# Optimization experiments

Measured on AMD Instinct MI355X. Metric: run time of the kernel, lower is better.

## Reference

```python
"""One inference step of a conditioned hybrid decoder trunk (DEPTH layers), prompt and sample groups.

Each layer:
  adaLN-modulated RMSNorm -> ONE combined input projection whose columns are split between two
  parallel head groups reading the same normalised input:
    A) dilated sliding-window attention, 8 heads x 64, LongNet mixture of (window, dilation) =
       (128,1), (512,4), (2048,16); each branch attends to distances 0, d, 2d, ..., window
       (keys gathered by stride); branches merged per position and head with weights
       proportional to their softmax denominators; partial rotary on the first 16 of 64 dims.
    B) mLSTM matrix memory, 4 heads x 128, exponential input gate, sigmoid forget gate,
       running-max stabiliser, exact chunkwise-parallel form.
  -> per-group RMSNorm (Hymba-style scaled normalisation), concatenation, ONE output
  projection, adaLN-gated residual add;
  adaLN-modulated RMSNorm -> PEER product-key retrieval over 128^2 single-neuron experts,
  adaLN-gated residual add.
Final RMSNorm.

Inputs
  x_prompt (BATCH, SEQ, D_MODEL): positions 0..SEQ-1
  x_sample (DEC_BATCH, DEC_SEQ, D_MODEL): positions PAST_LEN..PAST_LEN+DEC_SEQ-1
  cache_k, cache_v (DEPTH, DEC_BATCH, WB, 8, 64), WB = min(2048, PAST_LEN): rotated keys and
      values of the last WB past positions, oldest first
  state_C (DEPTH, DEC_BATCH, 4, 128, 128), state_n (DEPTH, DEC_BATCH, 4, 128),
  state_m (DEPTH, DEC_BATCH, 4): stabilised mLSTM memory, normaliser and running max
  c_prompt (BATCH, D_MODEL), c_sample (DEC_BATCH, D_MODEL): conditioning vectors
Output tuple
  y_prompt (BATCH, SEQ, D_MODEL), y_sample (DEC_BATCH, DEC_SEQ, D_MODEL),
  k_prompt, v_prompt (DEPTH, BATCH, min(2048, SEQ), 8, 64)     last window rows of the prompt
  k_sample, v_sample (DEPTH, DEC_BATCH, DEC_SEQ, 8, 64)         new rows of the sample tokens
  C_prompt (DEPTH, BATCH, 4, 128, 128), n_prompt (DEPTH, BATCH, 4, 128), m_prompt (DEPTH, BATCH, 4)
  C_sample (DEPTH, DEC_BATCH, 4, 128, 128), n_sample (DEPTH, DEC_BATCH, 4, 128), m_sample (DEPTH, DEC_BATCH, 4)
"""
import functools
import jax
import jax.numpy as jnp
from jax import lax
import numpy as np

D_MODEL = 1024
BATCH = 1
SEQ = 16384
DEPTH = 1
DEC_BATCH = 128
DEC_SEQ = 8
PAST_LEN = 8192

ATT_HEAD_DIM = 64
ATT_WIDTH = D_MODEL // 2
ATT_HEADS = ATT_WIDTH // ATT_HEAD_DIM
ROT_DIM = ATT_HEAD_DIM // 4
ROPE_THETA = 500000.0
DILATED_BRANCHES = ((128, 1), (512, 4), (2048, 16))
WINDOW_MAX = 2048
ATT_BLOCK = 128
MLSTM_WIDTH = D_MODEL - ATT_WIDTH
MLSTM_HEADS = 4
MLSTM_HEAD_DIM = MLSTM_WIDTH // MLSTM_HEADS
MLSTM_CHUNK = 128
FORGET_BIAS = 3.0
MIX_WIDTH = ATT_WIDTH + MLSTM_WIDTH
IN_COLS = 3 * ATT_WIDTH + 4 * MLSTM_WIDTH + 2 * MLSTM_HEADS
PEER_HEADS = 8
PEER_NKEYS = 128
PEER_EXPERTS = PEER_NKEYS * PEER_NKEYS
PEER_QDIM = 256
PEER_HALF = PEER_QDIM // 2
PEER_TOPK = 16
PEER_BLOCK = 256
EPS = 1e-6


def rmsnorm(x, g):
    xf = x.astype(jnp.float32)
    y = xf * lax.rsqrt(jnp.mean(xf * xf, axis=-1, keepdims=True) + EPS)
    return (y * g.astype(jnp.float32)).astype(x.dtype)


def ada_modulation(c, w_ada, b_ada):
    mod = jax.nn.silu(c) @ w_ada + b_ada
    return [m[:, None, :] for m in jnp.split(mod, 6, axis=-1)]


def rope(x, pos):
    half = ROT_DIM // 2
    inv_freq = ROPE_THETA ** (-(jnp.arange(half, dtype=jnp.float32) * 2.0 / ROT_DIM))
    ang = pos.astype(jnp.float32)[:, None] * inv_freq[None, :]
    cos = jnp.cos(ang)[None, :, None, :]
    sin = jnp.sin(ang)[None, :, None, :]
    xr = x[..., :ROT_DIM].astype(jnp.float32)
    x1, x2 = xr[..., :half], xr[..., half:]
    rot = jnp.concatenate([x1 * cos - x2 * sin, x1 * sin + x2 * cos], axis=-1)
    return jnp.concatenate([rot.astype(x.dtype), x[..., ROT_DIM:]], axis=-1)


def dilated_branch_prompt(q, k, v, window, dil):
    B, S, H, Dh = q.shape
    nk = window // dil
    unit = dil * ATT_BLOCK
    Sp = -(-S // unit) * unit
    M = Sp // dil
    nb = M // ATT_BLOCK

    def split(a):
        a = jnp.pad(a, ((0, 0), (0, Sp - S), (0, 0), (0, 0)))
        a = a.reshape(B, M, dil, H, Dh).transpose(0, 2, 1, 3, 4)
        return a.reshape(B, dil, nb, ATT_BLOCK, H, Dh)

    def with_prev(a):
        prev = jnp.pad(a, ((0, 0), (0, 0), (1, 0), (0, 0), (0, 0), (0, 0)))[:, :, :-1]
        return jnp.concatenate([prev, a], axis=3)

    qb = split(q)
    kc = with_prev(split(k))
    vc = with_prev(split(v))
    s = jnp.einsum('brnqhd,brnkhd->brnhqk', qb, kc,
                   preferred_element_type=jnp.float32) * (ATT_HEAD_DIM ** -0.5)
    i = jnp.arange(ATT_BLOCK)[:, None]
    j = jnp.arange(2 * ATT_BLOCK)[None, :]
    dist = ATT_BLOCK + i - j
    blk = jnp.arange(nb)[:, None, None]
    valid = (dist >= 0) & (dist <= nk) & (blk * ATT_BLOCK + j - ATT_BLOCK >= 0)
    s = jnp.where(valid[None, None, :, None], s, -jnp.inf)
    m = jnp.max(s, axis=-1)
    p = jnp.exp(s - m[..., None])
    l = jnp.sum(p, axis=-1)
    o = jnp.einsum('brnhqk,brnkhd->brnqhd', p, vc.astype(jnp.float32))
    o = o / jnp.swapaxes(l, -1, -2)[..., None]
    lse = jnp.swapaxes(m + jnp.log(l), -1, -2)
    o = o.reshape(B, dil, M, H, Dh).transpose(0, 2, 1, 3, 4).reshape(B, Sp, H, Dh)[:, :S]
    lse = lse.reshape(B, dil, M, H).transpose(0, 2, 1, 3).reshape(B, Sp, H)[:, :S]
    return o, lse


def dilated_branch_sample(q, kall, vall, window, dil, wb):
    T = q.shape[1]
    nk = window // dil
    idx = wb + jnp.arange(T)[:, None] - dil * jnp.arange(nk + 1)[None, :]
    valid = idx >= 0
    idxc = jnp.clip(idx, 0)
    kg = kall[:, idxc]
    vg = vall[:, idxc]
    s = jnp.einsum('bthd,btjhd->bthj', q, kg,
                   preferred_element_type=jnp.float32) * (ATT_HEAD_DIM ** -0.5)
    s = jnp.where(valid[None, :, None, :], s, -jnp.inf)
    m = jnp.max(s, axis=-1)
    p = jnp.exp(s - m[..., None])
    l = jnp.sum(p, axis=-1)
    o = jnp.einsum('bthj,btjhd->bthd', p, vg.astype(jnp.float32)) / l[..., None]
    return o, m + jnp.log(l)


def combine_branches(outs, lses):
    w = jax.nn.softmax(jnp.stack(lses, axis=0), axis=0)
    return jnp.einsum('nbsh,nbshd->bshd', w, jnp.stack(outs, axis=0))


def att_prompt(q, k, v):
    outs, lses = [], []
    for window, dil in DILATED_BRANCHES:
        o, lse = dilated_branch_prompt(q, k, v, window, dil)
        outs.append(o)
        lses.append(lse)
    keep = min(WINDOW_MAX, q.shape[1])
    return combine_branches(outs, lses), (k[:, -keep:], v[:, -keep:])


def att_sample(q, k, v, k_buf, v_buf):
    wb = k_buf.shape[1]
    kall = jnp.concatenate([k_buf.astype(k.dtype), k], axis=1)
    vall = jnp.concatenate([v_buf.astype(v.dtype), v], axis=1)
    outs, lses = [], []
    for window, dil in DILATED_BRANCHES:
        o, lse = dilated_branch_sample(q, kall, vall, window, dil, wb)
        outs.append(o)
        lses.append(lse)
    return combine_branches(outs, lses), (k, v)


def mlstm_chunk(carry, inp):
    C, n, m = carry
    q, k, v, ig, lf = inp
    L = q.shape[2]
    F = jnp.cumsum(lf, axis=-1)
    causal = jnp.tril(jnp.ones((L, L), dtype=bool))
    logD = jnp.where(causal, F[..., :, None] - F[..., None, :] + ig[..., None, :], -jnp.inf)
    inter = F + m[..., None]
    m_t = jnp.maximum(jnp.max(logD, axis=-1), inter)
    Dm = jnp.exp(logD - m_t[..., None])
    a_inter = jnp.exp(inter - m_t)
    qk = jnp.einsum('bhtd,bhsd->bhts', q, k) * Dm
    num = jnp.einsum('bhts,bhsd->bhtd', qk, v) + a_inter[..., None] * jnp.einsum('bhvk,bhtk->bhtv', C, q)
    den = jnp.sum(qk, axis=-1) + a_inter * jnp.einsum('bhk,bhtk->bht', n, q)
    h = num / jnp.maximum(jnp.abs(den), jnp.exp(-m_t))[..., None]
    m_new = m_t[..., -1]
    w_s = jnp.exp(F[..., -1:] - F + ig - m_new[..., None])
    decay = jnp.exp(F[..., -1] + m - m_new)
    C_new = decay[..., None, None] * C + jnp.einsum('bhs,bhsv,bhsk->bhvk', w_s, v, k)
    n_new = decay[..., None] * n + jnp.einsum('bhs,bhsk->bhk', w_s, k)
    return (C_new, n_new, m_new), h


def mlstm_run(q, k, v, ig, lf, C0, n0, m0, chunk):
    B, S, H, Dh = q.shape
    nc = S // chunk

    def to_chunks(a):
        return a.reshape(B, nc, chunk, H, -1).transpose(1, 0, 3, 2, 4)

    xs = (to_chunks(q), to_chunks(k), to_chunks(v),
          to_chunks(ig[..., None])[..., 0], to_chunks(lf[..., None])[..., 0])
    (C, n, m), h = lax.scan(mlstm_chunk, (C0, n0, m0), xs)
    h = h.transpose(1, 0, 3, 2, 4).reshape(B, S, H, Dh)
    return h, (C, n, m)


def mlstm_prompt(q, k, v, ig, lf):
    B, S, H, Dh = q.shape
    C0 = jnp.zeros((B, H, Dh, Dh), jnp.float32)
    n0 = jnp.zeros((B, H, Dh), jnp.float32)
    m0 = jnp.zeros((B, H), jnp.float32)
    return mlstm_run(q, k, v, ig, lf, C0, n0, m0, min(MLSTM_CHUNK, S))


def mlstm_sample(q, k, v, ig, lf, C0, n0, m0):
    return mlstm_run(q, k, v, ig, lf, C0.astype(jnp.float32), n0.astype(jnp.float32),
                     m0.astype(jnp.float32), q.shape[1])


def peer_ffn(h, w_pq, keys_a, keys_b, peer_u, peer_v):
    T, D = h.shape
    Tp = -(-T // PEER_BLOCK) * PEER_BLOCK
    hp = jnp.pad(h, ((0, Tp - T), (0, 0))).reshape(Tp // PEER_BLOCK, PEER_BLOCK, D)

    def block(xb):
        q = (xb @ w_pq).reshape(PEER_BLOCK, PEER_HEADS, PEER_QDIM)
        sa = jnp.einsum('thd,hnd->thn', q[..., :PEER_HALF], keys_a, preferred_element_type=jnp.float32)
        sb = jnp.einsum('thd,hnd->thn', q[..., PEER_HALF:], keys_b, preferred_element_type=jnp.float32)
        va, ia = lax.top_k(sa, PEER_TOPK)
        vb, ib = lax.top_k(sb, PEER_TOPK)
        cand = (va[..., :, None] + vb[..., None, :]).reshape(PEER_BLOCK, PEER_HEADS, PEER_TOPK * PEER_TOPK)
        sc, ic = lax.top_k(cand, PEER_TOPK)
        ea = jnp.take_along_axis(ia, ic // PEER_TOPK, axis=-1)
        eb = jnp.take_along_axis(ib, ic % PEER_TOPK, axis=-1)
        e = ea * PEER_NKEYS + eb
        g = jax.nn.softmax(sc, axis=-1)
        act = jax.nn.gelu(jnp.einsum('thkd,td->thk', peer_u[e], xb,
                                     preferred_element_type=jnp.float32), approximate=False)
        coef = (g * act).astype(xb.dtype)
        return jnp.einsum('thk,thkd->td', coef, peer_v[e])

    return lax.map(block, hp).reshape(Tp, D)[:T]


def decoder_layer(x, c, pos, att_fn, mlstm_fn, w_ada, b_ada, g_mix, w_in, b_gates, g_grp,
                  w_out, g_ffn, w_pq, keys_a, keys_b, peer_u, peer_v):
    B, S, D = x.shape
    sh_a, sc_a, gt_a, sh_f, sc_f, gt_f = ada_modulation(c, w_ada, b_ada)
    h = rmsnorm(x, g_mix) * (1 + sc_a) + sh_a
    proj = h @ w_in
    A, M, H = ATT_WIDTH, MLSTM_WIDTH, MLSTM_HEADS
    cuts = [int(t) for t in np.cumsum([A, A, A, M, M, M, M, H])]
    aq, ak, av, mq, mk, mv, mo, mi, mf = jnp.split(proj, cuts, axis=-1)
    aq = rope(aq.reshape(B, S, ATT_HEADS, ATT_HEAD_DIM), pos)
    ak = rope(ak.reshape(B, S, ATT_HEADS, ATT_HEAD_DIM), pos)
    av = av.reshape(B, S, ATT_HEADS, ATT_HEAD_DIM)
    att, att_state = att_fn(aq, ak, av)
    f32 = jnp.float32
    ig = mi.astype(f32) + b_gates[:H].astype(f32)
    lf = jax.nn.log_sigmoid(mf.astype(f32) + b_gates[H:].astype(f32))
    mq = mq.reshape(B, S, H, MLSTM_HEAD_DIM).astype(f32)
    mk = mk.reshape(B, S, H, MLSTM_HEAD_DIM).astype(f32) * (MLSTM_HEAD_DIM ** -0.5)
    mv = mv.reshape(B, S, H, MLSTM_HEAD_DIM).astype(f32)
    hm, mlstm_state = mlstm_fn(mq, mk, mv, ig, lf)
    hm = hm.reshape(B, S, M) * jax.nn.sigmoid(mo.astype(f32))
    mixed = jnp.concatenate([rmsnorm(att.reshape(B, S, A).astype(x.dtype), g_grp[:A]),
                             rmsnorm(hm.astype(x.dtype), g_grp[A:])], axis=-1)
    x = x + gt_a * (mixed @ w_out)
    h2 = rmsnorm(x, g_ffn) * (1 + sc_f) + sh_f
    y = peer_ffn(h2.reshape(B * S, D), w_pq, keys_a, keys_b, peer_u, peer_v).reshape(B, S, D)
    x = x + gt_f * y
    return x, att_state, mlstm_state


def setup_inputs(seed: int = 0) -> dict:
    key = jax.random.key(seed)
    ks = jax.random.split(key, 24)
    f32 = jnp.float32
    D = D_MODEL
    wb = min(WINDOW_MAX, PAST_LEN)

    def nrm(k, shape, s):
        return jax.random.normal(k, shape, f32) * s

    b_gates = jnp.concatenate([nrm(ks[12], (DEPTH, MLSTM_HEADS), 0.1),
                               FORGET_BIAS + nrm(ks[13], (DEPTH, MLSTM_HEADS), 0.1)], axis=-1)
    return {
        'x_prompt': nrm(ks[0], (BATCH, SEQ, D), 1.0),
        'x_sample': nrm(ks[1], (DEC_BATCH, DEC_SEQ, D), 1.0),
        'cache_k': nrm(ks[2], (DEPTH, DEC_BATCH, wb, ATT_HEADS, ATT_HEAD_DIM), 1.0),
        'cache_v': nrm(ks[3], (DEPTH, DEC_BATCH, wb, ATT_HEADS, ATT_HEAD_DIM), 1.0),
        'state_C': nrm(ks[4], (DEPTH, DEC_BATCH, MLSTM_HEADS, MLSTM_HEAD_DIM, MLSTM_HEAD_DIM), 0.1),
        'state_n': nrm(ks[5], (DEPTH, DEC_BATCH, MLSTM_HEADS, MLSTM_HEAD_DIM), 0.3),
        'state_m': jax.random.uniform(ks[6], (DEPTH, DEC_BATCH, MLSTM_HEADS), f32, 1.0, 3.0),
        'c_prompt': nrm(ks[7], (BATCH, D), 1.0),
        'c_sample': nrm(ks[8], (DEC_BATCH, D), 1.0),
        'w_ada': nrm(ks[9], (DEPTH, D, 6 * D), 0.5 * D ** -0.5),
        'b_ada': nrm(ks[10], (DEPTH, 6 * D), 0.1),
        'g_mix': 1.0 + nrm(ks[11], (DEPTH, D), 0.05),
        'w_in': nrm(ks[14], (DEPTH, D, IN_COLS), D ** -0.5),
        'b_gates': b_gates,
        'g_grp': 1.0 + nrm(ks[15], (DEPTH, MIX_WIDTH), 0.05),
        'w_out': nrm(ks[16], (DEPTH, MIX_WIDTH, D), MIX_WIDTH ** -0.5),
        'g_ffn': 1.0 + nrm(ks[17], (DEPTH, D), 0.05),
        'w_pq': nrm(ks[18], (DEPTH, D, PEER_HEADS * PEER_QDIM), D ** -0.5),
        'peer_keys_a': nrm(ks[19], (DEPTH, PEER_HEADS, PEER_NKEYS, PEER_HALF), PEER_HALF ** -0.5),
        'peer_keys_b': nrm(ks[20], (DEPTH, PEER_HEADS, PEER_NKEYS, PEER_HALF), PEER_HALF ** -0.5),
        'peer_u': nrm(ks[21], (DEPTH, PEER_EXPERTS, D), D ** -0.5),
        'peer_v': nrm(ks[22], (DEPTH, PEER_EXPERTS, D), (PEER_HEADS * PEER_TOPK) ** -0.5),
        'g_final': 1.0 + nrm(ks[23], (D,), 0.05),
    }


def reference(x_prompt, x_sample, cache_k, cache_v, state_C, state_n, state_m, c_prompt, c_sample,
              w_ada, b_ada, g_mix, w_in, b_gates, g_grp, w_out, g_ffn, w_pq,
              peer_keys_a, peer_keys_b, peer_u, peer_v, g_final):
    S = x_prompt.shape[1]
    T = x_sample.shape[1]
    pos_p = jnp.arange(S, dtype=jnp.int32)
    pos_s = PAST_LEN + jnp.arange(T, dtype=jnp.int32)
    xp, xs = x_prompt, x_sample
    kp, vp, ksm, vsm, Cp, nP, mP, Cs, nS, mS = [], [], [], [], [], [], [], [], [], []
    for l in range(DEPTH):
        w = (w_ada[l], b_ada[l], g_mix[l], w_in[l], b_gates[l], g_grp[l], w_out[l], g_ffn[l],
             w_pq[l], peer_keys_a[l], peer_keys_b[l], peer_u[l], peer_v[l])
        xp, (k1, v1), (C1, n1, m1) = decoder_layer(xp, c_prompt, pos_p, att_prompt, mlstm_prompt, *w)
        att_s = functools.partial(att_sample, k_buf=cache_k[l], v_buf=cache_v[l])
        mlstm_s = functools.partial(mlstm_sample, C0=state_C[l], n0=state_n[l], m0=state_m[l])
        xs, (k2, v2), (C2, n2, m2) = decoder_layer(xs, c_sample, pos_s, att_s, mlstm_s, *w)
        kp.append(k1); vp.append(v1); Cp.append(C1); nP.append(n1); mP.append(m1)
        ksm.append(k2); vsm.append(v2); Cs.append(C2); nS.append(n2); mS.append(m2)
    y_prompt = rmsnorm(xp, g_final)
    y_sample = rmsnorm(xs, g_final)
    return (y_prompt, y_sample, jnp.stack(kp), jnp.stack(vp), jnp.stack(ksm), jnp.stack(vsm),
            jnp.stack(Cp), jnp.stack(nP), jnp.stack(mP), jnp.stack(Cs), jnp.stack(nS), jnp.stack(mS))
```

## Files before the change

### kernel.hip

```cpp
#include <hip/hip_runtime.h>
#include <cstdio>
#include <cstdint>
#include <cmath>
#ifndef MK_ONE_LAUNCH
#define MK_ONE_LAUNCH 1
#endif
#define LAS __attribute__((address_space(3)))
#define GAS __attribute__((address_space(1)))
typedef unsigned short bf16;
typedef short bf16x8 __attribute__((ext_vector_type(8)));
typedef float f32x4 __attribute__((ext_vector_type(4)));
typedef float f32x2 __attribute__((ext_vector_type(2)));
typedef unsigned u32x4 __attribute__((ext_vector_type(4)));
typedef unsigned u32x2 __attribute__((ext_vector_type(2)));

constexpr int NP = 16384, NSMP = 1024, MT = NP + NSMP, DM = 1024;
constexpr int NWAVES = 8, NTHREADS = 512, NPH = 11;
constexpr int P1W = 2560;
constexpr int C_AQ = 0, C_AK = 512, C_MQ = 1024, C_MO = 1536, C_MK = 2048;
constexpr int R_MVT = 0, R_AVT = 512;
constexpr size_t MiB = 1u << 20;
constexpr size_t WS_CTL = 0, CTL_ZERO_BYTES = 1 * MiB;
constexpr size_t WS_MOD = 1 * MiB, WS_ROPE = 5 * MiB, WS_IG = 7 * MiB, WS_LF = 8 * MiB, WS_BS = 9 * MiB, WS_CMB = 10 * MiB, WS_CH = 11 * MiB;
constexpr size_t WS_WIN = 12 * MiB, WS_WOUT = 20 * MiB, WS_WPQ = 22 * MiB, WS_KEYS = 26 * MiB, WS_U = 27 * MiB, WS_V = 59 * MiB;
constexpr size_t WS_H = 91 * MiB, WS_P1 = 125 * MiB, WS_PT = 210 * MiB, WS_VT4 = 261 * MiB, WS_VT16 = 277 * MiB, WS_ATT = 293 * MiB, WS_HMS = 310 * MiB;
constexpr size_t WS_MIX = 312 * MiB, WS_X1 = 346 * MiB, WS_QP = 414 * MiB, WS_DC = 482 * MiB, WS_DN = 514 * MiB, WS_CPREV = 515 * MiB, WS_NPREV = 531 * MiB, WS_SELE = 532 * MiB, WS_SELG = 541 * MiB, WS_HM = 550 * MiB, WS_SSA = 567 * MiB, WS_SSM = 568 * MiB, WS_END = 569 * MiB;
constexpr size_t O_YP = 0, O_YS = 16777216, O_KP = 17825792, O_VP = 18874368, O_KS = 19922944, O_VS = 20447232, O_CP = 20971520, O_NP = 21037056, O_MP = 21037568,
                 O_CS = 21037572, O_NS = 29426180, O_MS = 29491716, O_END = 29492228;
constexpr int CW_BAR = 4096;
constexpr int RING_BYTES = 131072, LDS_BYTES = 147456, LDSCTL_OFF = LDS_BYTES - 1024;
constexpr float EPS = 1e-6f;

struct Args { const float* in[23]; float* out; unsigned char* ws; int ph_lo, ph_hi; };

__device__ __forceinline__ unsigned f2bf(float f) { unsigned u = __builtin_bit_cast(unsigned, f); return (u + 0x7fffu + ((u >> 16) & 1u)) >> 16; }
__device__ __forceinline__ unsigned pk2(float lo, float hi) { return f2bf(lo) | (f2bf(hi) << 16); }
__device__ __forceinline__ float bf_lo(unsigned w) { return __uint_as_float(w << 16); }
__device__ __forceinline__ float bf_hi(unsigned w) { return __uint_as_float(w & 0xffff0000u); }
__device__ __forceinline__ float wave_sum(float v) {
#pragma unroll
    for (int o = 1; o < 64; o <<= 1) v += __shfl_xor(v, o);
    return v;
}
__device__ __forceinline__ f32x4 mfma16(bf16x8 a, bf16x8 b, f32x4 c) { return __builtin_amdgcn_mfma_f32_16x16x32_bf16(a, b, c, 0, 0, 0); }
__device__ __forceinline__ bf16x8 ldfrag(const bf16* p) { return *(const bf16x8*)p; }
__device__ __forceinline__ bf16x8 pack8(f32x4 a, f32x4 b) { u32x4 w; w.x = pk2(a[0], a[1]); w.y = pk2(a[2], a[3]); w.z = pk2(b[0], b[1]); w.w = pk2(b[2], b[3]); return __builtin_bit_cast(bf16x8, w); }
__device__ __forceinline__ float sigmoidf_(float x) { return __builtin_amdgcn_rcpf(1.f + __expf(-x)); }
#define LDS_WAIT() asm volatile("s_waitcnt lgkmcnt(0)" ::: "memory")
namespace pg8 {
#define PG8_LAS __attribute__((address_space(3)))
typedef unsigned short bf16_t;
typedef short bf16x8 __attribute__((ext_vector_type(8)));
typedef float f32x4 __attribute__((ext_vector_type(4)));
typedef unsigned u32x4 __attribute__((ext_vector_type(4)));
constexpr int BM = 256, BK = 64, HALF = 128, HTB = HALF * BK * 2  , STAGE_BYTES = 8 * HTB, NXCD = 8, WGM = 8;

__host__ __device__ __forceinline__ int lds_byte(int r, int c) { const int st = (r >> 4) * 2 + (c >> 5), rr = r & 15, cc = c & 31, ob = rr * 64 + cc * 2; return st * 1024 + (ob ^ (((ob >> 9) & 1) << 5)); }
__host__ __device__ __forceinline__ void stage_rc(int b, int& R, int& C) { const int st = b / 1024, sb = b % 1024, swz = sb ^ (((sb >> 9) & 1) << 5); R = (st >> 1) * 16 + swz / 64; C = (st & 1) * 32 + (swz % 64) / 2; }
__host__ __device__ __forceinline__ int perm32(int rho) { const int n = rho >> 4, i = rho & 15; return 8 * (i >> 2) + 4 * n + (i & 3); }

struct Unit { int pm, pn, half; };
struct Gemm { const bf16_t* A; const bf16_t* Bt; int M, N, K; const bf16_t* A2; const bf16_t* Bt2; };

struct StaticOrder {
    int nM, nN, nwg, G, c;
    __host__ __device__ void init(int M, int N, int G_, int c_) { nM = M / BM; nN = N / BM; nwg = nM * nN; G = G_; c = c_; }
    __host__ __device__ bool next(int i, Unit& u) const {
        const long L = (long)i * G + c; if (L >= nwg) return false;
        int wgid = (int)L; { const int q = nwg / NXCD, r = nwg % NXCD, xcd = wgid % NXCD, off = wgid / NXCD; wgid = (xcd < r ? xcd * (q + 1) : r * (q + 1) + (xcd - r) * q) + off; }
        const int nig = WGM * nN, gid = wgid / nig, fm = gid * WGM, gsz = (nM - fm) < WGM ? (nM - fm) : WGM;
        u.pm = fm + ((wgid % nig) % gsz); u.pn = (wgid % nig) / gsz; return true;
    }
    __device__ __forceinline__ void a_ready(const Unit&) const {}
    __device__ __forceinline__ void done(const Unit&) const {}
};
struct PairOrder {
    StaticOrder S;
    __host__ __device__ bool next(int i, Unit& u) const { if (!S.next(i >> 1, u)) return false; u.half = i & 1; return true; }
    __device__ __forceinline__ void a_ready(const Unit&) const {}
    __device__ __forceinline__ void done(const Unit&) const {}
};

__device__ __forceinline__ unsigned cvt_pk_bf16(float lo, float hi) { unsigned r; asm volatile("v_cvt_pk_bf16_f32 %0, %1, %2" : "=v"(r) : "v"(lo), "v"(hi)); return r; }
typedef float f32x2 __attribute__((ext_vector_type(2)));
__device__ __forceinline__ f32x2 gelu_pk(f32x2 v) {
    const f32x2 av = __builtin_elementwise_abs(v), d = av * 0.2316418882f + 1.0f;
    f32x2 t; t.x = __builtin_amdgcn_rcpf(d.x); t.y = __builtin_amdgcn_rcpf(d.y);
    f32x2 q = t * 0.5307027145f + (-0.7265760135f); q = q * t + 0.7107068705f; q = q * t + (-0.142248368f); q = q * t + 0.127414796f; q = q * t;
    const f32x2 s = (v * v) * (-0.72134752044f);
    f32x2 e; e.x = __builtin_amdgcn_exp2f(s.x); e.y = __builtin_amdgcn_exp2f(s.y);
    const f32x2 m = v * (q * e), r = v - m;
    f32x2 o; o.x = v.x < 0.f ? m.x : r.x; o.y = v.y < 0.f ? m.y : r.y; return o;
}

template <int ACT  > struct EpiBf16 {
    static constexpr bool PERM = true, AFTER_DRAIN = false, PAIR = false; static_assert(ACT == 0 || ACT == 1, "EpiBf16: ACT is 0 (none) or 1 (gelu_pk)");
    bf16_t* O; int ldc; const float* bias; int split_cols; size_t split_stride; float scale0;
    __device__ __forceinline__ void operator()(const f32x4 (&acc)[2][2][4][2], const Unit& u, int wr, int wc, int fr, int fq) const {
        const int row0 = u.pm * BM + wr * 64 + fr; int colt = u.pn * BM; bf16_t* base = O;
        float sc = 1.f; if (split_cols) { const int t = colt / split_cols; base += (size_t)t * split_stride; colt -= t * split_cols; if (t == 0) sc = scale0; }
        const int col0 = colt + wc * 32 + 8 * fq, bcol0 = u.pn * BM + wc * 32 + 8 * fq;
        f32x4 bv[2][2];
#pragma unroll
        for (int bj = 0; bj < 2; ++bj)
#pragma unroll
            for (int n = 0; n < 2; ++n) bv[bj][n] = bias ? *(const f32x4*)(bias + bcol0 + bj * HALF + 4 * n) : (f32x4){0.f, 0.f, 0.f, 0.f};
#pragma unroll
        for (int ai = 0; ai < 2; ++ai)
#pragma unroll
            for (int m = 0; m < 4; ++m) { bf16_t* rowp = base + (size_t)(row0 + ai * HALF + m * 16) * ldc + col0;
#pragma unroll
                for (int bj = 0; bj < 2; ++bj) { f32x4 v0 = acc[ai][bj][m][0] + bv[bj][0], v1 = acc[ai][bj][m][1] + bv[bj][1];
                    if (ACT == 1) { f32x2 a = gelu_pk((f32x2){v0[0], v0[1]}), b = gelu_pk((f32x2){v0[2], v0[3]}), c = gelu_pk((f32x2){v1[0], v1[1]}), d = gelu_pk((f32x2){v1[2], v1[3]});
                        v0 = (f32x4){a.x, a.y, b.x, b.y}; v1 = (f32x4){c.x, c.y, d.x, d.y}; }
                    v0 = v0 * sc; v1 = v1 * sc; u32x4 w; w.x = cvt_pk_bf16(v0[0], v0[1]); w.y = cvt_pk_bf16(v0[2], v0[3]); w.z = cvt_pk_bf16(v1[0], v1[1]); w.w = cvt_pk_bf16(v1[2], v1[3]);
                    *(u32x4*)(rowp + bj * HALF) = w; } }
    }
};
template <class Epi, class Sched, bool ALIGN_EPI = false, bool SP2 = false>
__device__ __forceinline__ void gemm_phase(PG8_LAS unsigned char* lds, const Gemm g, const Sched& S, const Epi& E) {
    const int tid = threadIdx.x, wid = __builtin_amdgcn_readfirstlane(tid >> 6), lane = tid & 63, wr = wid >> 2, wc = wid & 3, fr = lane & 15, fq = lane >> 4;
    const int K = g.K, nt = K / BK;
    unsigned voffA[2], voffB[2];
#pragma unroll
    for (int i = 0; i < 2; ++i) { int R, C; stage_rc(tid * 16 + i * 8192, R, C); const int Rb = Epi::PERM ? ((R & ~31) + perm32(R & 31)) : R;
        voffA[i] = (unsigned)(R * K + C) * 2u; voffB[i] = (unsigned)(Rb * K + C) * 2u; }
    const size_t kstep = (size_t)(BK * 2);
    const size_t hstep = (size_t)HALF * K * 2;
    const size_t tstep = 2 * hstep;
    const unsigned ldsw = (unsigned)wid * 1024u;
    const int aoff = lds_byte(wr * 64 + fr, fq * 8), boff = lds_byte(wc * 32 + fr, fq * 8);
#define PG8_SA(b, h) (((b) * 2 + (h)) * HTB)
#define PG8_SB(b, h) ((4 + (b) * 2 + (h)) * HTB)
#define PG8_STAGE(bufoff, gbase, voff) do { _Pragma("unroll") for (int _i = 0; _i < 2; ++_i) \
        __builtin_amdgcn_global_load_lds((const unsigned*)((const char*)(gbase) + (voff)[_i]), (PG8_LAS unsigned*)(lds + (bufoff) + ldsw + _i * 8192), 16, 0, 0); } while (0)
#define PG8_LDA(dst, b, h) do { _Pragma("unroll") for (int m = 0; m < 4; ++m) _Pragma("unroll") for (int k = 0; k < 2; ++k) dst[m][k] = *(const PG8_LAS bf16x8*)(lds + PG8_SA(b, h) + aoff + m * 2048 + k * 1024); } while (0)
#define PG8_LDB(dst, b, h) do { _Pragma("unroll") for (int n = 0; n < 2; ++n) _Pragma("unroll") for (int k = 0; k < 2; ++k) dst[n][k] = *(const PG8_LAS bf16x8*)(lds + PG8_SB(b, h) + boff + n * 2048 + k * 1024); } while (0)
#define PG8_MMA(ai, bj, At, Bt) do { __builtin_amdgcn_s_setprio(1); _Pragma("unroll") for (int m = 0; m < 4; ++m) _Pragma("unroll") for (int n = 0; n < 2; ++n) _Pragma("unroll") for (int k = 0; k < 2; ++k) \
        acc[ai][bj][m][n] = __builtin_amdgcn_mfma_f32_16x16x32_bf16(Bt[n][k], At[m][k], acc[ai][bj][m][n], 0, 0, 0); __builtin_amdgcn_s_setprio(0); } while (0)
#define PG8_WAIT_V(n) asm volatile("s_waitcnt vmcnt(" #n ")" ::: "memory")
#define PG8_WAIT_L(n) asm volatile("s_waitcnt lgkmcnt(" #n ")" ::: "memory")
#define PG8_BAR __builtin_amdgcn_s_barrier()
#define PG8_SCHED __builtin_amdgcn_sched_barrier(0)
    Unit cur, nxt; int ui = 0;
    if (!S.next(0, cur)) return;
    f32x4 acc[2][2][4][2];
#pragma unroll
    for (int a = 0; a < 2; ++a)
#pragma unroll
        for (int b = 0; b < 2; ++b)
#pragma unroll
            for (int m = 0; m < 4; ++m)
#pragma unroll
                for (int n = 0; n < 2; ++n) acc[a][b][m][n] = (f32x4){0.f, 0.f, 0.f, 0.f};
    bf16x8 At[4][2], B0[2][2], B1[2][2];
    const char* cA; const char* cB;
    if constexpr (Epi::PAIR) { cA = (const char*)(cur.half ? g.A2 : g.A) + (size_t)cur.pm * tstep; cB = (const char*)(cur.half ? g.Bt2 : g.Bt) + (size_t)cur.pn * tstep; }
    else { cA = (const char*)g.A + (size_t)cur.pm * tstep; cB = (const char*)g.Bt + (size_t)cur.pn * tstep; }
    S.a_ready(cur);
    if constexpr (SP2) {
        PG8_STAGE(PG8_SB(0, 0), cB, voffB); PG8_STAGE(PG8_SB(0, 1), cB + hstep, voffB); PG8_STAGE(PG8_SA(0, 0), cA, voffA); PG8_STAGE(PG8_SA(0, 1), cA + hstep, voffA);
        if (wr == 1) PG8_BAR;
        PG8_WAIT_V(2); PG8_BAR;
        PG8_STAGE(PG8_SB(1, 0), cB + kstep, voffB); PG8_STAGE(PG8_SA(1, 0), cA + kstep, voffA); PG8_STAGE(PG8_SB(1, 1), cB + hstep + kstep, voffB);
        PG8_WAIT_V(6); PG8_BAR;
    } else {
        PG8_STAGE(PG8_SB(0, 0), cB, voffB); PG8_STAGE(PG8_SA(0, 0), cA, voffA); PG8_STAGE(PG8_SB(0, 1), cB + hstep, voffB); PG8_STAGE(PG8_SA(0, 1), cA + hstep, voffA);
        if (wr == 1) PG8_BAR;
        PG8_WAIT_V(4); PG8_BAR;
        PG8_STAGE(PG8_SB(1, 0), cB + kstep, voffB); PG8_STAGE(PG8_SA(1, 0), cA + kstep, voffA); PG8_STAGE(PG8_SB(1, 1), cB + hstep + kstep, voffB);
        PG8_WAIT_V(6); PG8_BAR;
    }
    for (;;) {
        const bool has_next = S.next(ui + 1, nxt);
        const char* nA; const char* nB;
        if constexpr (Epi::PAIR) { nA = has_next ? (const char*)(nxt.half ? g.A2 : g.A) + (size_t)nxt.pm * tstep : cA; nB = has_next ? (const char*)(nxt.half ? g.Bt2 : g.Bt) + (size_t)nxt.pn * tstep : cB; }
        else { nA = has_next ? (const char*)g.A + (size_t)nxt.pm * tstep : cA; nB = has_next ? (const char*)g.Bt + (size_t)nxt.pn * tstep : cB; }
        for (int t = 0; t < nt; t += 2) {
            const bool last = (t == nt - 2);
            const char* a1 = cA + (size_t)(t + 1) * kstep;
            const char* a2 = last ? nA : cA + (size_t)(t + 2) * kstep; const char* b2 = last ? nB : cB + (size_t)(t + 2) * kstep;
            const char* a3 = a2 + kstep; const char* b3 = b2 + kstep;
            if (last && has_next) S.a_ready(nxt);
            if constexpr (SP2) {
            PG8_LDB(B0, 0, 0); PG8_LDB(B1, 0, 1); PG8_SCHED; PG8_LDA(At, 0, 0); PG8_STAGE(PG8_SA(1, 1), a1 + hstep, voffA);
            PG8_WAIT_V(8); PG8_WAIT_L(0); PG8_BAR; PG8_MMA(0, 0, At, B0); PG8_MMA(0, 1, At, B1); PG8_BAR; PG8_SCHED;
            PG8_LDA(At, 0, 1); PG8_STAGE(PG8_SB(0, 0), b2, voffB); PG8_STAGE(PG8_SB(0, 1), b2 + hstep, voffB); PG8_STAGE(PG8_SA(0, 0), a2, voffA);
            PG8_WAIT_V(8); PG8_WAIT_L(0); PG8_BAR; PG8_MMA(1, 0, At, B0); PG8_MMA(1, 1, At, B1); PG8_BAR; PG8_SCHED;
            PG8_LDB(B0, 1, 0); PG8_LDB(B1, 1, 1); PG8_SCHED; PG8_LDA(At, 1, 0); PG8_STAGE(PG8_SA(0, 1), a2 + hstep, voffA);
            PG8_WAIT_V(8); PG8_WAIT_L(0); PG8_BAR; PG8_MMA(0, 0, At, B0); PG8_MMA(0, 1, At, B1); PG8_BAR; PG8_SCHED;
            PG8_LDA(At, 1, 1); PG8_STAGE(PG8_SB(1, 0), b3, voffB); PG8_STAGE(PG8_SB(1, 1), b3 + hstep, voffB); PG8_STAGE(PG8_SA(1, 0), a3, voffA);
            PG8_WAIT_V(8); PG8_WAIT_L(0); PG8_BAR; PG8_MMA(1, 0, At, B0); PG8_MMA(1, 1, At, B1); PG8_BAR; PG8_SCHED;
            } else {
            PG8_LDB(B0, 0, 0); PG8_SCHED; PG8_LDA(At, 0, 0); PG8_STAGE(PG8_SA(1, 1), a1 + hstep, voffA);
            PG8_WAIT_L(8); PG8_BAR; PG8_WAIT_L(0); PG8_MMA(0, 0, At, B0); PG8_BAR; PG8_SCHED;
            PG8_LDB(B1, 0, 1); PG8_STAGE(PG8_SB(0, 0), b2, voffB);
            PG8_BAR; PG8_WAIT_L(0); PG8_MMA(0, 1, At, B1); PG8_BAR;
            PG8_LDA(At, 0, 1); PG8_STAGE(PG8_SA(0, 0), a2, voffA);
            PG8_BAR; PG8_WAIT_L(0); PG8_MMA(1, 0, At, B0); PG8_BAR; PG8_SCHED;
            PG8_STAGE(PG8_SB(0, 1), b2 + hstep, voffB);
            PG8_WAIT_V(6); PG8_BAR; PG8_MMA(1, 1, At, B1); PG8_BAR;
            PG8_LDB(B0, 1, 0); PG8_SCHED; PG8_LDA(At, 1, 0); PG8_STAGE(PG8_SA(0, 1), a2 + hstep, voffA);
            PG8_WAIT_L(8); PG8_BAR; PG8_WAIT_L(0); PG8_MMA(0, 0, At, B0); PG8_BAR; PG8_SCHED;
            PG8_LDB(B1, 1, 1); PG8_STAGE(PG8_SB(1, 0), b3, voffB);
            PG8_BAR; PG8_WAIT_L(0); PG8_MMA(0, 1, At, B1); PG8_BAR;
            PG8_LDA(At, 1, 1); PG8_STAGE(PG8_SA(1, 0), a3, voffA);
            PG8_BAR; PG8_WAIT_L(0); PG8_MMA(1, 0, At, B0); PG8_BAR; PG8_SCHED;
            PG8_STAGE(PG8_SB(1, 1), b3 + hstep, voffB);
            PG8_WAIT_V(6); PG8_BAR; PG8_MMA(1, 1, At, B1); PG8_BAR;
            }
        }
        if constexpr (ALIGN_EPI) { if (wr == 0) PG8_BAR; }
        if constexpr (Epi::PAIR) { if (cur.half == 0) E.mid(acc, cur, wr, wc, fr, fq); else E(acc, cur, wr, wc, fr, fq); }
        else if constexpr (!Epi::AFTER_DRAIN) { E(acc, cur, wr, wc, fr, fq); S.done(cur); }
        if (!has_next) break;
        if (!(Epi::PAIR && cur.half == 0))
#pragma unroll
        for (int a = 0; a < 2; ++a)
#pragma unroll
            for (int b = 0; b < 2; ++b)
#pragma unroll
                for (int m = 0; m < 4; ++m)
#pragma unroll
                    for (int n = 0; n < 2; ++n) acc[a][b][m][n] = (f32x4){0.f, 0.f, 0.f, 0.f};
        cur = nxt; cA = nA; cB = nB; ++ui;
        if constexpr (ALIGN_EPI) { if (wr == 1) PG8_BAR; }
    }
    PG8_WAIT_V(0);
    if constexpr (!ALIGN_EPI) { if (wr == 0) PG8_BAR; }
    PG8_BAR;
    if constexpr (Epi::AFTER_DRAIN) { E.fused(acc, cur, wr, wc, fr, fq, lds, wid, lane); S.done(cur); }
#undef PG8_SA
#undef PG8_SB
#undef PG8_STAGE
#undef PG8_LDA
#undef PG8_LDB
#undef PG8_MMA
#undef PG8_WAIT_V
#undef PG8_WAIT_L
#undef PG8_BAR
#undef PG8_SCHED
}
}
typedef GAS unsigned gu32;
#define RLX_AGENT __ATOMIC_RELAXED, __HIP_MEMORY_SCOPE_AGENT
#define XB_TMO      128
#define XB_XCNT(j)  (256  + 64 * (j))
#define XB_XSUB(j)  (1280 + 64 * (j))
#define XB_XGEN(j)  (2304 + 64 * (j))
#define XB_TOP      3328
#define XB_TOPGEN   3392
#define XCD_BAR_WORDS 3456
#define XB_SPIN_CAP (1u << 18)

__device__ __forceinline__ unsigned xb_ld(unsigned* p)              { return __hip_atomic_load(p, __ATOMIC_RELAXED, __HIP_MEMORY_SCOPE_AGENT); }
__device__ __forceinline__ unsigned xb_add(unsigned* p, unsigned v) { return __hip_atomic_fetch_add(p, v, __ATOMIC_RELAXED, __HIP_MEMORY_SCOPE_AGENT); }
__device__ __forceinline__ unsigned xb_xcc_id() { return (unsigned)__builtin_amdgcn_s_getreg((3 << 11) | 20) & 0xFu; }
#define XB_SPIN(cond, bar) do { unsigned _sp = 0; while (cond) { __builtin_amdgcn_s_sleep(1); \
    if ((++_sp & 255u) == 0u) { if (xb_ld(&(bar)[XB_TMO])) break; if (_sp > XB_SPIN_CAP) { atomicAdd(&(bar)[XB_TMO], 1u); break; } } } } while (0)

struct XcdBarrier {
    unsigned* bar; unsigned x;
    volatile LAS unsigned* st;
};

__device__ __forceinline__ XcdBarrier xcd_barrier_post(unsigned* bar, volatile LAS unsigned* st) {
    XcdBarrier b; b.bar = bar; b.x = xb_xcc_id(); b.st = st;
    if (threadIdx.x == 0) (void)xb_add(&bar[XB_XCNT(b.x)], 1u);
    return b;
}
__device__ __forceinline__ void xcd_barrier_complete(unsigned* bar, unsigned x, unsigned& nloc, unsigned& nx) {
    const unsigned G = gridDim.x * gridDim.y * gridDim.z;
    unsigned sum, cnt, mine, sp = 0u;
    for (;;) {
        sum = 0u; cnt = 0u; mine = 0u;
#pragma unroll
        for (unsigned j = 0; j < 16; ++j) { const unsigned c = xb_ld(&bar[XB_XCNT(j)]); sum += c; cnt += (c > 0u) ? 1u : 0u; mine = (j == x) ? c : mine; }
        if (sum == G) break;
        __builtin_amdgcn_s_sleep(1);
        if ((++sp & 255u) == 0u) { if (xb_ld(&bar[XB_TMO])) break; if (sp > XB_SPIN_CAP) { atomicAdd(&bar[XB_TMO], 1u); break; } }
    }
    nloc = mine > 0u ? mine : 1u; nx = cnt > 0u ? cnt : 1u;
}

__device__ __forceinline__ void xcd_barrier(const XcdBarrier& b) {
    asm volatile("s_waitcnt vmcnt(0)" ::: "memory");
    __syncthreads();
    if (threadIdx.x == 0) {
        unsigned* bar = b.bar;
        __builtin_amdgcn_s_waitcnt(0);
        unsigned nloc = b.st[0], nx = b.st[1];
        if (nloc == 0u) { xcd_barrier_complete(bar, b.x, nloc, nx); b.st[0] = nloc; b.st[1] = nx; }
        const unsigned old = xb_add(&bar[XB_XSUB(b.x)], 1u);
        const unsigned gen = old / nloc;
        if (old + 1u == (gen + 1u) * nloc) {
            __builtin_amdgcn_fence(__ATOMIC_RELEASE, "agent");
            asm volatile("s_waitcnt vmcnt(0)" ::: "memory");
            const unsigned og = xb_add(&bar[XB_TOP], 1u);
            const unsigned tg = og / nx;
            if (og + 1u == (tg + 1u) * nx) xb_add(&bar[XB_TOPGEN], 1u);
            else XB_SPIN(xb_ld(&bar[XB_TOPGEN]) == tg, bar);
            __builtin_amdgcn_fence(__ATOMIC_ACQUIRE, "agent");
            xb_add(&bar[XB_XGEN(b.x)], 1u);
            asm volatile("s_waitcnt vmcnt(0)" ::: "memory");
        } else {
            XB_SPIN(xb_ld(&bar[XB_XGEN(b.x)]) == gen, bar);
            __builtin_amdgcn_fence(__ATOMIC_ACQUIRE, "agent");
            asm volatile("s_waitcnt vmcnt(0)" ::: "memory");
        }
    }
    __syncthreads();
}
struct EpiStd {
    static constexpr bool PERM = true, AFTER_DRAIN = false, PAIR = false;
    bf16* P1; const float* rope; float* kp; float* ks;
    __device__ __forceinline__ void operator()(const pg8::f32x4 (&acc)[2][2][4][2], const pg8::Unit& u, int wr, int wc, int fr, int fq) const {
        const int blk = u.pn >> 1;
        const bool do_rope = (blk <= 1) && ((wc & 1) == 0);
        const float scale = blk == 0 ? 0.125f : (blk == 4 ? 0.08838834764831845f : 1.f);
        const int row0 = u.pm * 256 + wr * 64 + fr, colw = u.pn * 256 + wc * 32 + 8 * fq;
#pragma unroll
        for (int ai = 0; ai < 2; ++ai)
#pragma unroll
            for (int m = 0; m < 4; ++m) {
                const int r = row0 + ai * 128 + m * 16;
                f32x4 cs0 = {1.f, 1.f, 1.f, 1.f}, cs1 = cs0, sn0 = {0.f, 0.f, 0.f, 0.f}, sn1 = sn0;
                if (do_rope) { const int pi = r < NP ? r : NP + ((r - NP) & 7); const f32x4* rp = (const f32x4*)(rope + (size_t)pi * 16); cs0 = rp[0]; cs1 = rp[1]; sn0 = rp[2]; sn1 = rp[3]; }
#pragma unroll
                for (int bj = 0; bj < 2; ++bj) {
                    f32x4 v0 = acc[ai][bj][m][0], v1 = acc[ai][bj][m][1];
                    if (do_rope) {
                        f32x4 p0, p1;
#pragma unroll
                        for (int e = 0; e < 4; ++e) { p0[e] = __shfl_xor(v0[e], 16); p1[e] = __shfl_xor(v1[e], 16); }
                        if (fq == 0) { v0 = v0 * cs0 - p0 * sn0; v1 = v1 * cs1 - p1 * sn1; }
                        else if (fq == 1) { v0 = p0 * sn0 + v0 * cs0; v1 = p1 * sn1 + v1 * cs1; }
                    }
                    v0 = v0 * scale; v1 = v1 * scale;
                    u32x4 w; w.x = pg8::cvt_pk_bf16(v0[0], v0[1]); w.y = pg8::cvt_pk_bf16(v0[2], v0[3]); w.z = pg8::cvt_pk_bf16(v1[0], v1[1]); w.w = pg8::cvt_pk_bf16(v1[2], v1[3]);
                    *(u32x4*)(P1 + (size_t)r * P1W + colw + bj * 128) = w;
                    if (blk == 1 && r >= NP - 2048) {
                        const int col = colw + bj * 128 - C_AK;
                        float* dst = (r < NP ? kp + (size_t)(r - (NP - 2048)) * 512 : ks + (size_t)(r - NP) * 512) + col;
                        *(f32x4*)dst = v0; *(f32x4*)(dst + 4) = v1;
                    }
                }
            }
    }
};
struct EpiTr {
    static constexpr bool PERM = true, AFTER_DRAIN = false, PAIR = false;
    bf16* PT; float* vp; float* vs;
    __device__ __forceinline__ void operator()(const pg8::f32x4 (&acc)[2][2][4][2], const pg8::Unit& u, int wr, int wc, int fr, int fq) const {
        const int blk = u.pm >> 1;
        const int f0 = u.pm * 256 + wr * 64 + fr, tok0 = u.pn * 256 + wc * 32 + 8 * fq;
        const bool vout = (blk == 1) && (u.pn >= (NP - 2048) / 256);
#pragma unroll
        for (int ai = 0; ai < 2; ++ai)
#pragma unroll
            for (int m = 0; m < 4; ++m) {
                const int f = f0 + ai * 128 + m * 16;
#pragma unroll
                for (int bj = 0; bj < 2; ++bj) {
                    const int tk = tok0 + bj * 128;
                    const f32x4 v0 = acc[ai][bj][m][0], v1 = acc[ai][bj][m][1];
                    u32x4 w; w.x = pg8::cvt_pk_bf16(v0[0], v0[1]); w.y = pg8::cvt_pk_bf16(v0[2], v0[3]); w.z = pg8::cvt_pk_bf16(v1[0], v1[1]); w.w = pg8::cvt_pk_bf16(v1[2], v1[3]);
                    *(u32x4*)(PT + (size_t)f * MT + tk) = w;
                    if (vout) {
                        const int vf = f - R_AVT;
                        float* dst = (tk < NP ? vp + (size_t)(tk - (NP - 2048)) * 512 : vs + (size_t)(tk - NP) * 512) + vf;
#pragma unroll
                        for (int e = 0; e < 4; ++e) { dst[(size_t)e * 512] = v0[e]; dst[(size_t)(e + 4) * 512] = v1[e]; }
                    }
                }
            }
    }
};
struct EpiX1P {
    static constexpr bool PERM = true, AFTER_DRAIN = false, PAIR = true;
    const float* xp; const float* xs; const float* mod; const float* SSA; const float* SSM; float* x1;
    __device__ __forceinline__ void mid(pg8::f32x4 (&acc)[2][2][4][2], const pg8::Unit& u, int wr, int wc, int fr, int fq) const {
        const int row0 = u.pm * 256 + wr * 64 + fr;
#pragma unroll
        for (int ai = 0; ai < 2; ++ai)
#pragma unroll
            for (int m = 0; m < 4; ++m) {
                const int r = row0 + ai * 128 + m * 16;
                const f32x4 a0 = *(const f32x4*)(SSA + (size_t)r * 8), a1 = *(const f32x4*)(SSA + (size_t)r * 8 + 4), m0 = *(const f32x4*)(SSM + (size_t)r * 4);
                const float ssa = ((a0[0] + a0[1]) + (a0[2] + a0[3])) + ((a1[0] + a1[1]) + (a1[2] + a1[3])), ssm = (m0[0] + m0[1]) + (m0[2] + m0[3]);
                const float ratio = __builtin_amdgcn_rsqf(ssa * (1.f / 512.f) + EPS) * __builtin_amdgcn_sqrtf(ssm * (1.f / 512.f) + EPS);
#pragma unroll
                for (int bj = 0; bj < 2; ++bj) { acc[ai][bj][m][0] = acc[ai][bj][m][0] * ratio; acc[ai][bj][m][1] = acc[ai][bj][m][1] * ratio; }
            }
    }
    __device__ __forceinline__ void operator()(const pg8::f32x4 (&acc)[2][2][4][2], const pg8::Unit& u, int wr, int wc, int fr, int fq) const {
        const int row0 = u.pm * 256 + wr * 64 + fr, colw = u.pn * 256 + wc * 32 + 8 * fq;
#pragma unroll
        for (int ai = 0; ai < 2; ++ai)
#pragma unroll
            for (int m = 0; m < 4; ++m) {
                const int r = row0 + ai * 128 + m * 16;
                const int brow = r < NP ? 0 : 1 + ((r - NP) >> 3);
                const float* gt = mod + (size_t)brow * 6144 + 2048;
                const f32x4 s4 = *(const f32x4*)(SSM + (size_t)r * 4);
                const float ss = (s4[0] + s4[1]) + (s4[2] + s4[3]);
                const float rstd = 1.0f / sqrtf(ss * (1.f / 512.f) + EPS);
                const float* base = r < NP ? xp + (size_t)r * DM : xs + (size_t)(r - NP) * DM;
#pragma unroll
                for (int bj = 0; bj < 2; ++bj) {
                    const int col = colw + bj * 128;
                    const f32x4 x0 = *(const f32x4*)(base + col), x1v = *(const f32x4*)(base + col + 4), g0 = *(const f32x4*)(gt + col) * rstd, g1 = *(const f32x4*)(gt + col + 4) * rstd;
                    *(f32x4*)(x1 + (size_t)r * DM + col) = x0 + g0 * acc[ai][bj][m][0];
                    *(f32x4*)(x1 + (size_t)r * DM + col + 4) = x1v + g1 * acc[ai][bj][m][1];
                }
            }
    }
};
__device__ __forceinline__ void p0_transpose_item(const float* W, int ldw, int col0, int K, bf16* WT, int row_off, const float* kscale, LAS float* scr, int item, int nblk, int lane) {
    const int kb = item / nblk, nb = item % nblk, k0 = 64 * kb, n0 = 32 * nb;
    float tv[32];
#pragma unroll
    for (int i = 0; i < 32; ++i) { const int kk = 2 * i + (lane >> 5); tv[i] = W[(size_t)(k0 + kk) * ldw + col0 + n0 + (lane & 31)]; }
#pragma unroll
    for (int i = 0; i < 32; ++i) { const int kk = 2 * i + (lane >> 5); float v = tv[i]; if (kscale) v *= kscale[k0 + kk]; scr[kk * 33 + (lane & 31)] = v; }
    LDS_WAIT(); asm volatile("" ::: "memory");
    const int c = lane & 7;
#pragma unroll
    for (int j = 0; j < 4; ++j) { const int n = (lane >> 3) + 8 * j; const LAS float* s = scr + (8 * c) * 33 + n;
        u32x4 o; o.x = pk2(s[0 * 33], s[1 * 33]); o.y = pk2(s[2 * 33], s[3 * 33]); o.z = pk2(s[4 * 33], s[5 * 33]); o.w = pk2(s[6 * 33], s[7 * 33]);
        *(u32x4*)(WT + (size_t)(row_off + n0 + n) * K + k0 + 8 * c) = o; }
    LDS_WAIT(); asm volatile("" ::: "memory");
}
__device__ __forceinline__ void cvt512h(const float* src, bf16* dst, int lane) {
    const f32x4 a = *(const f32x4*)(src + 8 * lane), b = *(const f32x4*)(src + 8 * lane + 4);
    typedef _Float16 hv2 __attribute__((ext_vector_type(2)));
    u32x4 w; hv2 t;
    t[0] = (_Float16)a[0]; t[1] = (_Float16)a[1]; w.x = __builtin_bit_cast(unsigned, t); t[0] = (_Float16)a[2]; t[1] = (_Float16)a[3]; w.y = __builtin_bit_cast(unsigned, t);
    t[0] = (_Float16)b[0]; t[1] = (_Float16)b[1]; w.z = __builtin_bit_cast(unsigned, t); t[0] = (_Float16)b[2]; t[1] = (_Float16)b[3]; w.w = __builtin_bit_cast(unsigned, t);
    *(u32x4*)(dst + 8 * lane) = w;
}
__device__ __forceinline__ void cvt512(const float* src, bf16* dst, int lane) {
    const f32x4 a = *(const f32x4*)(src + 8 * lane), b = *(const f32x4*)(src + 8 * lane + 4);
    u32x4 w; w.x = pk2(a[0], a[1]); w.y = pk2(a[2], a[3]); w.z = pk2(b[0], b[1]); w.w = pk2(b[2], b[3]);
    *(u32x4*)(dst + 8 * lane) = w;
}
__device__ __forceinline__ void prep_weights_late(const Args& a, LAS unsigned char* lds, int wave, int lane, int widx, int nwork) {
    unsigned char* ws = a.ws;
    LAS float* scr = (LAS float*)(lds + wave * 16384);
    bf16* WoutT = (bf16*)(ws + WS_WOUT); bf16* WpqT = (bf16*)(ws + WS_WPQ); bf16* KEYS = (bf16*)(ws + WS_KEYS);
    for (int it = widx; it < 512 + 1024 + 512; it += nwork) {
        int r = it;
        if (r < 512) { const int hf = r >> 8;
            p0_transpose_item(a.in[15] + (size_t)hf * 512 * 1024, 1024, 0, 512, WoutT + (size_t)hf * 1024 * 512, 0, a.in[14] + hf * 512, scr, r & 255, 32, lane); continue; }
        r -= 512;
        if (r < 1024) { p0_transpose_item(a.in[17], 2048, 0, DM, WpqT, 0, nullptr, scr, r, 64, lane); continue; }
        r -= 1024;
        const int side = r >= 256 ? 1 : 0; if (side) r -= 256;
        const int h = r >> 5, rem = r & 31;
        cvt512(a.in[18 + side] + (size_t)h * 16384 + rem * 512, KEYS + (size_t)(h * 2 + side) * 16384 + rem * 512, lane);
    }
}
__device__ __forceinline__ void prep_tables(const Args& a, int lane, int widx, int nwork, int it_lo, int it_hi) {
    unsigned char* ws = a.ws;
    float* SCU = (float*)(ws + WS_CH) + 65536; float* SCV = (float*)(ws + WS_CH) + 131072;
    for (int it = it_lo + widx; it < it_hi; it += nwork) {
        const int tb = it >= 4096 ? 1 : 0; const int row0 = 4 * (it - tb * 4096);
        const float* src = a.in[20 + tb] + (size_t)row0 * DM + 16 * lane; unsigned char* dst = (unsigned char*)(ws + (tb ? WS_V : WS_U)) + (size_t)row0 * DM + 16 * lane;
        f32x4 v[4][4];
#pragma unroll
        for (int r = 0; r < 4; ++r)
#pragma unroll
            for (int q = 0; q < 4; ++q) v[r][q] = *(const f32x4*)(src + (size_t)r * DM + 4 * q);
#pragma unroll
        for (int r = 0; r < 4; ++r) {
            float am = 0.f;
#pragma unroll
            for (int q = 0; q < 4; ++q) am = fmaxf(fmaxf(am, fmaxf(fabsf(v[r][q][0]), fabsf(v[r][q][1]))), fmaxf(fabsf(v[r][q][2]), fabsf(v[r][q][3])));
#pragma unroll
            for (int o = 1; o < 64; o <<= 1) am = fmaxf(am, __shfl_xor(am, o));
            const float inv = am > 0.f ? 127.f / am : 0.f;
            u32x4 w;
#pragma unroll
            for (int q = 0; q < 4; ++q) { unsigned pk = 0;
#pragma unroll
                for (int e = 0; e < 4; ++e) pk |= ((unsigned)(int)rintf(v[r][q][e] * inv) & 0xffu) << (8 * e);
                w[q] = pk; }
            *(u32x4*)(dst + (size_t)r * DM) = w;
            if (lane == 0) (tb ? SCV : SCU)[row0 + r] = am * (1.f / 127.f);
        }
    }
}
__device__ __forceinline__ void phase0(const Args& a, LAS unsigned char* lds, int tid, int wave, int lane, int vcu, int G, int pmask) {
    unsigned char* ws = a.ws;
    float* mod = (float*)(ws + WS_MOD);
    {
        const float* cp = a.in[7]; const float* cs = a.in[8]; const float* wada = a.in[9]; const float* bada = a.in[10];
        LAS float* scr = (LAS float*)(lds + wave * 8704);
        LAS float* RED = (LAS float*)(lds + 81920);
        const int i16 = lane & 15, g = lane >> 4;
        for (int u = vcu; u < ((pmask & 1) ? 192 : 0); u += G) {
            const int n0 = 32 * u;
            f32x4 acc[2][9];
#pragma unroll
            for (int nt = 0; nt < 2; ++nt)
#pragma unroll
                for (int bt = 0; bt < 9; ++bt) acc[nt][bt] = (f32x4){0.f, 0.f, 0.f, 0.f};
#pragma unroll 1
            for (int ch = 0; ch < 2; ++ch) {
                const int k0 = 128 * wave + 64 * ch;
#pragma unroll 8
                for (int i = 0; i < 32; ++i) { const int kk = 2 * i + (lane >> 5); scr[kk * 33 + (lane & 31)] = wada[(size_t)(k0 + kk) * 6144 + n0 + (lane & 31)]; }
                LDS_WAIT(); asm volatile("" ::: "memory");
#pragma unroll
                for (int ks = 0; ks < 2; ++ks) {
                    bf16x8 ah[2], al[2];
#pragma unroll
                    for (int nt = 0; nt < 2; ++nt) { float v[8]; unsigned hb[8], lb[8];
#pragma unroll
                        for (int j = 0; j < 8; ++j) { v[j] = scr[(32 * ks + 8 * g + j) * 33 + 16 * nt + i16]; hb[j] = f2bf(v[j]); lb[j] = f2bf(v[j] - __uint_as_float(hb[j] << 16)); }
                        u32x4 wh, wl; wh.x = hb[0] | (hb[1] << 16); wh.y = hb[2] | (hb[3] << 16); wh.z = hb[4] | (hb[5] << 16); wh.w = hb[6] | (hb[7] << 16);
                        wl.x = lb[0] | (lb[1] << 16); wl.y = lb[2] | (lb[3] << 16); wl.z = lb[4] | (lb[5] << 16); wl.w = lb[6] | (lb[7] << 16);
                        ah[nt] = __builtin_bit_cast(bf16x8, wh); al[nt] = __builtin_bit_cast(bf16x8, wl); }
#pragma unroll
                    for (int bt = 0; bt < 9; ++bt) {
                        const int b = 16 * bt + i16; const int k = k0 + 32 * ks + 8 * g;
                        f32x4 c0 = {0.f, 0.f, 0.f, 0.f}, c1 = c0;
                        if (b < 129) { const float* cr = b == 0 ? cp + k : cs + (size_t)(b - 1) * DM + k; c0 = *(const f32x4*)cr; c1 = *(const f32x4*)(cr + 4); }
                        unsigned hb[8], lb[8];
#pragma unroll
                        for (int j = 0; j < 8; ++j) { const float c = j < 4 ? c0[j & 3] : c1[j & 3]; const float sv = c * __builtin_amdgcn_rcpf(1.f + __expf(-c)); hb[j] = f2bf(sv); lb[j] = f2bf(sv - __uint_as_float(hb[j] << 16)); }
                        u32x4 wh, wl; wh.x = hb[0] | (hb[1] << 16); wh.y = hb[2] | (hb[3] << 16); wh.z = hb[4] | (hb[5] << 16); wh.w = hb[6] | (hb[7] << 16);
                        wl.x = lb[0] | (lb[1] << 16); wl.y = lb[2] | (lb[3] << 16); wl.z = lb[4] | (lb[5] << 16); wl.w = lb[6] | (lb[7] << 16);
                        const bf16x8 bh = __builtin_bit_cast(bf16x8, wh), bl = __builtin_bit_cast(bf16x8, wl);
#pragma unroll
                        for (int nt = 0; nt < 2; ++nt) { acc[nt][bt] = mfma16(ah[nt], bh, acc[nt][bt]); acc[nt][bt] = mfma16(ah[nt], bl, acc[nt][bt]); acc[nt][bt] = mfma16(al[nt], bh, acc[nt][bt]); }
                    }
                }
                LDS_WAIT(); asm volatile("" ::: "memory");
            }
            __syncthreads();
            for (int r = 0; r < 2; ++r) {
                if ((wave >> 2) == r) {
                    LAS float* RG = (LAS float*)lds + (wave & 3) * (32 * 145);
#pragma unroll
                    for (int nt = 0; nt < 2; ++nt)
#pragma unroll
                        for (int bt = 0; bt < 9; ++bt)
#pragma unroll
                            for (int e = 0; e < 4; ++e) { LAS float* pp = RG + (16 * nt + 4 * g + e) * 145 + 16 * bt + i16; *pp = (r == 0 ? 0.f : *pp) + acc[nt][bt][e]; }
                }
                __syncthreads();
            }
            { const int n = tid & 31, bg = tid >> 5; const float bb = bada[n0 + n];
#pragma unroll
              for (int i = 0; i < 9; ++i) { const int b = bg * 9 + i; const LAS float* r0 = (const LAS float*)lds + n * 145 + b;
                  if (b < 129) mod[(size_t)b * 6144 + n0 + n] = ((r0[0] + r0[32 * 145]) + (r0[2 * 32 * 145] + r0[3 * 32 * 145])) + bb; } }
            __syncthreads();
        }
        __syncthreads();
    }
    const int gw = vcu * NWAVES + wave, NGW = G * NWAVES;
    {
        LAS float* scr = (LAS float*)(lds + wave * 16384);
        bf16* WinT = (bf16*)(ws + WS_WIN);
        for (int r = gw; r < ((pmask & 2) ? 7 * 256 : 0); r += NGW) {
            const int blk = r >> 8; const int src_col = blk == 0 ? 0 : blk == 1 ? 512 : blk == 2 ? 1536 : blk == 3 ? 3072 : blk == 4 ? 2048 : blk == 5 ? 2560 : 1024;
            p0_transpose_item(a.in[12], 3592, src_col, DM, WinT, 512 * blk, nullptr, scr, r & 255, 16, lane);
        }
    }
    float* rope = (float*)(ws + WS_ROPE);
    for (int i = vcu * NTHREADS + tid; i < ((pmask & 8) ? (NP + 8) * 8 : 0); i += G * NTHREADS) {
        const int pi = i >> 3, f = i & 7; const double pos = pi < NP ? (double)pi : (double)(8192 + (pi - NP));
        const double invf = f == 0 ? 1.0 : f == 1 ? 0.19392274474868576 : f == 2 ? 0.03760603093086393 : f == 3 ? 0.007292664737217109 : f == 4 ? 0.001414213562373095
                          : f == 5 ? 0.0002742481756762073 : f == 6 ? 5.318295896944988e-05 : 1.031338537721246e-05;
        const double ang = pos * invf;
        rope[(size_t)pi * 16 + f] = (float)cos(ang); rope[(size_t)pi * 16 + 8 + f] = (float)sin(ang);
    }
}
template <bool FIRST>
__device__ __forceinline__ void phase_norm(const Args& a, LAS unsigned char* lds, int tid, int wave, int lane, int vcu, int G) {
    unsigned char* ws = a.ws;
    const float* mod = (const float*)(ws + WS_MOD);
    const float* gvec = a.in[FIRST ? 11 : 16];
    bf16* H = (bf16*)(ws + WS_H);
    LAS float* WG = (LAS float*)lds;
    if (FIRST) {
        for (int i = tid; i < DM * 8; i += NTHREADS) WG[(i & 7) * DM + (i >> 3)] = a.in[12][(size_t)(i >> 3) * 3592 + 3584 + (i & 7)];
        __syncthreads();
    }
    const int sh_off = FIRST ? 0 : 3072, sc_off = FIRST ? 1024 : 4096;
    const int gw = vcu * NWAVES + wave, NGW = G * NWAVES;
    const int nit = G == 256 ? 5 : (MT + 2 * NGW - 1) / (2 * NGW);
    for (int it = 0; it < nit; ++it) {
        int rr[2];
#pragma unroll
        for (int k = 0; k < 2; ++k) { const int slot = 2 * it + k;
            rr[k] = G == 256 ? ((slot < 8 || (slot == 8 && wave < 4)) ? 68 * vcu + (slot < 8 ? wave + 8 * slot : 64 + wave) : MT) : gw + slot * NGW; }
        f32x4 vv[2][4];
#pragma unroll
        for (int k = 0; k < 2; ++k) { const int r = rr[k]; if (r < MT) {
            const float* xrow = FIRST ? (r < NP ? a.in[0] + (size_t)r * DM : a.in[1] + (size_t)(r - NP) * DM) : (const float*)(ws + WS_X1) + (size_t)r * DM;
#pragma unroll
            for (int j = 0; j < 4; ++j) vv[k][j] = *(const f32x4*)(xrow + 4 * lane + 256 * j); } }
#pragma unroll
        for (int k = 0; k < 2; ++k) { const int r = rr[k]; if (r < MT) {
        const int brow = r < NP ? 0 : 1 + ((r - NP) >> 3);
        const float* mrow = mod + (size_t)brow * 6144;
        float ss = 0.f;
#pragma unroll
        for (int j = 0; j < 4; ++j) ss += (vv[k][j][0] * vv[k][j][0] + vv[k][j][1] * vv[k][j][1]) + (vv[k][j][2] * vv[k][j][2] + vv[k][j][3] * vv[k][j][3]);
        const float rstd = 1.0f / sqrtf(wave_sum(ss) * (1.f / DM) + EPS);
        float gp[8];
#pragma unroll
        for (int e = 0; e < 8; ++e) gp[e] = 0.f;
#pragma unroll
        for (int j = 0; j < 4; ++j) {
            const int c = 4 * lane + 256 * j;
            const f32x4 g = *(const f32x4*)(gvec + c), sc = *(const f32x4*)(mrow + sc_off + c), sh = *(const f32x4*)(mrow + sh_off + c);
            f32x4 h = (vv[k][j] * rstd) * g * (sc + 1.0f) + sh;
            u32x2 w; w.x = pk2(h[0], h[1]); w.y = pk2(h[2], h[3]);
            *(u32x2*)(H + (size_t)r * DM + c) = w;
            if (FIRST) {
#pragma unroll
                for (int e = 0; e < 8; ++e) { const f32x4 w4 = *(const LAS f32x4*)(WG + e * DM + c); gp[e] += (h[0] * w4[0] + h[1] * w4[1]) + (h[2] * w4[2] + h[3] * w4[3]); }
            }
        }
        if (FIRST) {
#pragma unroll
            for (int e = 0; e < 8; ++e) gp[e] = wave_sum(gp[e]);
            if (lane < 4) { const float bi = a.in[13][lane], bf = a.in[13][4 + lane];
                float ig = 0.f, fg = 0.f;
#pragma unroll
                for (int e = 0; e < 4; ++e) { if (lane == e) { ig = gp[e]; fg = gp[4 + e]; } }
                ig += bi; fg += bf;
                const float lf = fminf(fg, 0.f) - log1pf(__expf(-fabsf(fg)));
                ((float*)(ws + WS_IG))[(size_t)r * 4 + lane] = ig; ((float*)(ws + WS_LF))[(size_t)r * 4 + lane] = lf; }
        }
        } }
    }
}
__device__ __forceinline__ float bfv(bf16 v) { return __uint_as_float((unsigned)v << 16); }
template <int MASK> __device__ __forceinline__ void phase3(const Args& a, LAS unsigned char* lds, int tid, int wave, int lane, int vcu, int G) {
    unsigned char* ws = a.ws;
    const bf16* P1 = (const bf16*)(ws + WS_P1); const bf16* PT = (const bf16*)(ws + WS_PT);
    const float* IG = (const float*)(ws + WS_IG); const float* LF = (const float*)(ws + WS_LF);
    const int i16 = lane & 15, g = lane >> 4;
    const int gw = vcu * NWAVES + wave, NGW = G * NWAVES;
    if (MASK & 1) {
        bf16* ATT = (bf16*)(ws + WS_ATT);
        LAS float* ST = (LAS float*)lds;
        struct SState { float m, l; f32x4 o; };
#define SA_UPD(S, sc, mult, v4) do { const float mn_ = fmaxf((S).m, (sc)); const float fo_ = __expf((S).m - mn_), pn_ = (mult) * __expf((sc) - mn_); \
            (S).l = (S).l * fo_ + pn_; (S).o = (S).o * fo_ + (v4) * pn_; (S).m = mn_; } while (0)
#define SA_DOT(qv, kv4, out) do { float d_ = ((qv)[0] * (kv4)[0] + (qv)[1] * (kv4)[1]) + ((qv)[2] * (kv4)[2] + (qv)[3] * (kv4)[3]); \
            d_ += __builtin_bit_cast(float, __builtin_amdgcn_update_dpp(0, __builtin_bit_cast(int, d_), 0xB1, 0xF, 0xF, true)); \
            d_ += __builtin_bit_cast(float, __builtin_amdgcn_update_dpp(0, __builtin_bit_cast(int, d_), 0x4E, 0xF, 0xF, true)); \
            d_ += __builtin_bit_cast(float, __builtin_amdgcn_update_dpp(0, __builtin_bit_cast(int, d_), 0x141, 0xF, 0xF, true)); \
            d_ += __builtin_bit_cast(float, __builtin_amdgcn_update_dpp(0, __builtin_bit_cast(int, d_), 0x140, 0xF, 0xF, true)); (out) = d_; } while (0)
        for (int u = vcu; u < 256; u += G) {
            const int b = u >> 1, h = (u & 1) * 4 + g;
            const float* ck = a.in[2] + ((size_t)b * 2048 + 2048) * 512 + h * 64 + 4 * i16;
            const float* cv = a.in[3] + ((size_t)b * 2048 + 2048) * 512 + h * 64 + 4 * i16;
            const float* kn = a.out + O_KS + (size_t)b * 8 * 512 + h * 64 + 4 * i16;
            const float* vn = a.out + O_VS + (size_t)b * 8 * 512 + h * 64 + 4 * i16;
            f32x4 q[8];
#pragma unroll
            for (int t = 0; t < 8; ++t) { const u32x2 qw = *(const u32x2*)(P1 + (size_t)(NP + b * 8 + t) * P1W + C_AQ + h * 64 + 4 * i16); q[t] = (f32x4){bf_lo(qw.x), bf_hi(qw.x), bf_lo(qw.y), bf_hi(qw.y)}; }
            f32x4 qown = q[0];
#pragma unroll
            for (int t = 1; t < 8; ++t) if (wave == t) qown = q[t];
            const int r4 = wave & 3;
            SState sF, sM0, sM1, sN[8];
            sF.m = -1e30f; sF.l = 0.f; sF.o = (f32x4){0.f, 0.f, 0.f, 0.f}; sM0 = sF; sM1 = sF;
#pragma unroll
            for (int t = 0; t < 8; ++t) sN[t] = sF;
            for (int j0 = 33; j0 < 129; j0 += 8) {
                f32x4 kv[8], vv[8];
#pragma unroll
                for (int x = 0; x < 8; ++x) { const long p = wave - 16 * (j0 + x); kv[x] = __builtin_nontemporal_load((const f32x4*)(ck + p * 512)); vv[x] = __builtin_nontemporal_load((const f32x4*)(cv + p * 512)); }
#pragma unroll
                for (int x = 0; x < 8; ++x) { float sc; SA_DOT(qown, kv[x], sc); SA_UPD(sF, sc, 1.f, vv[x]); }
            }
            {
                f32x4 qa = q[0], qb = q[4];
#pragma unroll
                for (int t = 1; t < 4; ++t) if (r4 == t) { qa = q[t]; qb = q[t + 4]; }
                const int ibase = 33 + 48 * (wave >> 2);
                for (int i0 = 0; i0 < 48; i0 += 8) {
                    f32x4 kv[8], vv[8];
#pragma unroll
                    for (int x = 0; x < 8; ++x) { const long p = r4 - 4 * (ibase + i0 + x); kv[x] = __builtin_nontemporal_load((const f32x4*)(ck + p * 512)); vv[x] = __builtin_nontemporal_load((const f32x4*)(cv + p * 512)); }
#pragma unroll
                    for (int x = 0; x < 8; ++x) {
                        const int da = 4 * (ibase + i0 + x), db = da + 4;
                        const float ma = (da <= 512 ? 1.f : 0.f) + ((da & 15) == 0 ? 1.f : 0.f), mb = (db <= 512 ? 1.f : 0.f) + ((db & 15) == 0 ? 1.f : 0.f);
                        float sa, sb; SA_DOT(qa, kv[x], sa); SA_DOT(qb, kv[x], sb);
                        if (ma > 0.f) SA_UPD(sM0, sa, ma, vv[x]);
                        if (mb > 0.f) SA_UPD(sM1, sb, mb, vv[x]);
                    }
                }
            }
            for (int i0 = 0; i0 < 20; i0 += 4) {
                f32x4 kv[4], vv[4];
#pragma unroll
                for (int x = 0; x < 4; ++x) { int i = i0 + x; i = i < 17 ? i : 16; const long p = -128 + 17 * wave + i;
                    kv[x] = *(const f32x4*)(p < 0 ? ck + p * 512 : kn + p * 512); vv[x] = *(const f32x4*)(p < 0 ? cv + p * 512 : vn + p * 512); }
#pragma unroll
                for (int x = 0; x < 4; ++x) {
                    const int i = i0 + x; const bool rowok = i < 17; const int p = -128 + 17 * wave + (rowok ? i : 16);
#pragma unroll
                    for (int t = 0; t < 8; ++t) {
                        const int dist = t - p;
                        const float mult = rowok && dist >= 0 ? ((dist <= 128 ? 1.f : 0.f) + (((dist & 3) == 0 && dist <= 512) ? 1.f : 0.f) + (((dist & 15) == 0) ? 1.f : 0.f)) : 0.f;
                        if (mult > 0.f) { float sc; SA_DOT(q[t], kv[x], sc); SA_UPD(sN[t], sc, mult, vv[x]); }
                    }
                }
            }
            if (wave < 4) { const float mn = fmaxf(sM0.m, sF.m), f0 = __expf(sM0.m - mn), f1 = __expf(sF.m - mn); sM0.l = sM0.l * f0 + sF.l * f1; sM0.o = sM0.o * f0 + sF.o * f1; sM0.m = mn; }
            else          { const float mn = fmaxf(sM1.m, sF.m), f0 = __expf(sM1.m - mn), f1 = __expf(sF.m - mn); sM1.l = sM1.l * f0 + sF.l * f1; sM1.o = sM1.o * f0 + sF.o * f1; sM1.m = mn; }
            __syncthreads();
            {
                LAS float* mine = ST + (size_t)wave * (10 * 384) + lane * 6;
#define SA_PUT(slot, S) do { LAS float* p_ = mine + (slot) * 384; p_[0] = (S).m; p_[1] = (S).l; p_[2] = (S).o[0]; p_[3] = (S).o[1]; p_[4] = (S).o[2]; p_[5] = (S).o[3]; } while (0)
                SA_PUT(0, sM0); SA_PUT(1, sM1);
#pragma unroll
                for (int t = 0; t < 8; ++t) SA_PUT(2 + t, sN[t]);
            }
            __syncthreads();
            {
                const int t = wave;
                SState acc; acc.m = -1e30f; acc.l = 0.f; acc.o = (f32x4){0.f, 0.f, 0.f, 0.f};
#pragma unroll
                for (int k = 0; k < 10; ++k) {
                    const int srcw = k < 8 ? k : (t & 3) + 4 * (k - 8), slot = k < 8 ? 2 + t : (t < 4 ? 0 : 1);
                    const LAS float* p_ = ST + (size_t)srcw * (10 * 384) + slot * 384 + lane * 6;
                    const float m2 = p_[0], l2 = p_[1]; const f32x4 o2 = {p_[2], p_[3], p_[4], p_[5]};
                    const float mn = fmaxf(acc.m, m2), f0 = __expf(acc.m - mn), f1 = __expf(m2 - mn);
                    acc.l = acc.l * f0 + l2 * f1; acc.o = acc.o * f0 + o2 * f1; acc.m = mn;
                }
                const float inv = 1.f / acc.l; const float o0 = acc.o[0] * inv, o1 = acc.o[1] * inv, o2 = acc.o[2] * inv, o3 = acc.o[3] * inv;
                float sq = (o0 * o0 + o1 * o1) + (o2 * o2 + o3 * o3); sq += __shfl_xor(sq, 1); sq += __shfl_xor(sq, 2); sq += __shfl_xor(sq, 4); sq += __shfl_xor(sq, 8);
                u32x2 w; w.x = pk2(o0, o1); w.y = pk2(o2, o3); *(u32x2*)(ATT + (size_t)(NP + b * 8 + t) * 512 + h * 64 + 4 * i16) = w;
                if (i16 == 0) ((float*)(ws + WS_SSA))[(size_t)(NP + b * 8 + t) * 8 + h] = sq;
            }
        }
        __syncthreads();
    }
    if (MASK & 2) {
        LAS float* wl = (LAS float*)lds; LAS unsigned char* LK = lds + 1024;
        float* BS = (float*)(ws + WS_BS); float* CMB = (float*)(ws + WS_CMB); float* CH = (float*)(ws + WS_CH);
        float* DC = (float*)(ws + WS_DC); float* DN = (float*)(ws + WS_DN);
        for (int u = vcu; u < 512; u += G) {
            const int c = u >> 2, hd = u & 3;
            __syncthreads();
            for (int x = tid; x < 128 * 16; x += NTHREADS) { const int row = x >> 4, ch = x & 15;
                *(LAS u32x4*)(LK + row * 272 + 16 * ch) = *(const u32x4*)(P1 + ((size_t)128 * c + row) * P1W + C_MK + hd * 128 + 8 * ch); }
            if (wave == 0) {
                const int t = 128 * c + 2 * lane;
                const float lf0 = LF[(size_t)t * 4 + hd], lf1 = LF[(size_t)(t + 1) * 4 + hd], ig0 = IG[(size_t)t * 4 + hd], ig1 = IG[(size_t)(t + 1) * 4 + hd];
                float S = lf0 + lf1;
#pragma unroll
                for (int o = 1; o < 64; o <<= 1) { const float n = __shfl_up(S, o); if (lane >= o) S += n; }
                const float F1 = S, F0 = S - lf1, b0 = ig0 - F0, b1 = ig1 - F1;
                float Mx = fmaxf(b0, b1);
#pragma unroll
                for (int o = 1; o < 64; o <<= 1) { const float n = __shfl_up(Mx, o); if (lane >= o) Mx = fmaxf(Mx, n); }
                float Mp = __shfl_up(Mx, 1); if (lane == 0) Mp = -INFINITY;
                const float cm0 = fmaxf(Mp, b0), cm1 = Mx;
                const float FL = __shfl(S, 63), cmL = __shfl(Mx, 63);
                BS[(size_t)t * 4 + hd] = b0; BS[(size_t)(t + 1) * 4 + hd] = b1; CMB[(size_t)t * 4 + hd] = cm0; CMB[(size_t)(t + 1) * 4 + hd] = cm1;
                if (lane == 0) { CH[c * 4 + hd] = FL; CH[1024 + c * 4 + hd] = cmL; }
                wl[2 * lane] = __expf(b0 - cmL); wl[2 * lane + 1] = __expf(b1 - cmL);
            }
            __syncthreads();
            f32x4 acc[8], accn[8];
#pragma unroll
            for (int n = 0; n < 8; ++n) { acc[n] = (f32x4){0.f, 0.f, 0.f, 0.f}; accn[n] = acc[n]; }
            const bf16* vt = PT + (size_t)(R_MVT + hd * 128 + 16 * wave + i16) * MT + 128 * c + 8 * g;
            const int q4 = i16 >> 2, p4 = i16 & 3;
#pragma unroll
            for (int ks = 0; ks < 4; ++ks) {
                const u32x4 aw = __builtin_bit_cast(u32x4, ldfrag(vt + 32 * ks));
                const f32x4 w0 = *(const LAS f32x4*)(wl + 32 * ks + 8 * g), w1 = *(const LAS f32x4*)(wl + 32 * ks + 8 * g + 4);
                u32x4 as, a1;
                as.x = pk2(bf_lo(aw.x) * w0[0], bf_hi(aw.x) * w0[1]); as.y = pk2(bf_lo(aw.y) * w0[2], bf_hi(aw.y) * w0[3]);
                as.z = pk2(bf_lo(aw.z) * w1[0], bf_hi(aw.z) * w1[1]); as.w = pk2(bf_lo(aw.w) * w1[2], bf_hi(aw.w) * w1[3]);
                a1.x = pk2(w0[0], w0[1]); a1.y = pk2(w0[2], w0[3]); a1.z = pk2(w1[0], w1[1]); a1.w = pk2(w1[2], w1[3]);
                const bf16x8 af = __builtin_bit_cast(bf16x8, as), af1 = __builtin_bit_cast(bf16x8, a1);
#pragma unroll
                for (int n = 0; n < 8; ++n) {
                    typedef short v4i16_t __attribute__((ext_vector_type(4)));
                    const v4i16_t lo = __builtin_amdgcn_ds_read_tr16_b64_v4i16((LAS v4i16_t*)(LK + (32 * ks + 8 * g + q4) * 272 + 32 * n + 8 * p4));
                    const v4i16_t hi = __builtin_amdgcn_ds_read_tr16_b64_v4i16((LAS v4i16_t*)(LK + (32 * ks + 8 * g + 4 + q4) * 272 + 32 * n + 8 * p4));
                    const bf16x8 bfr = {lo[0], lo[1], lo[2], lo[3], hi[0], hi[1], hi[2], hi[3]};
                    acc[n] = mfma16(af, bfr, acc[n]); if (wave == 0) accn[n] = mfma16(af1, bfr, accn[n]); }
            }
            float* dc = DC + (size_t)(c * 4 + hd) * 16384;
#pragma unroll
            for (int n = 0; n < 8; ++n)
#pragma unroll
                for (int e = 0; e < 4; ++e) dc[(16 * wave + 4 * g + e) * 128 + 16 * n + i16] = acc[n][e];
            if (wave == 0 && g == 0) {
#pragma unroll
                for (int n = 0; n < 8; ++n) DN[(size_t)(c * 4 + hd) * 128 + 16 * n + i16] = accn[n][0];
            }
        }
        __syncthreads();
    }
    if (MASK & 4) {
        LAS float* QS = (LAS float*)lds; LAS float* KS = QS + 1024; LAS float* VS = KS + 1024; LAS float* SC = VS + 1024;
        bf16* HM = (bf16*)(ws + WS_HM); float* SSM = (float*)(ws + WS_SSM); LAS float* HB = SC + 256;
        for (int ub = vcu; ub < 512; ub += G)
            { const int b = ub >> 2, hd = ub & 3;
                __syncthreads();
                for (int i = tid; i < 3072; i += NTHREADS) { const int which = i >> 10, t = (i >> 7) & 7, d = i & 127; const size_t R = NP + 8 * b + t;
                    QS[i] = which == 0 ? bfv(P1[R * P1W + C_MQ + hd * 128 + d]) : which == 1 ? bfv(P1[R * P1W + C_MK + hd * 128 + d]) : bfv(PT[(size_t)(R_MVT + hd * 128 + d) * MT + R]); }
                if (tid == 0) {
                    const float m0 = a.in[6][b * 4 + hd]; float F = 0.f, cm = m0; float bb[8];
#pragma unroll
                    for (int t = 0; t < 8; ++t) { const size_t R = NP + 8 * b + t; F += LF[R * 4 + hd]; bb[t] = IG[R * 4 + hd] - F; cm = fmaxf(cm, bb[t]);
                        SC[t] = F; SC[8 + t] = bb[t]; SC[16 + t] = cm; SC[24 + t] = __expf(m0 - cm); SC[32 + t] = F + cm; }
#pragma unroll
                    for (int s = 0; s < 8; ++s) SC[40 + s] = __expf(bb[s] - cm);
                    SC[48] = __expf(m0 - cm); SC[49] = F + cm;
                }
                __syncthreads();
                if (tid < 64) {
                    const int t = tid >> 3, s = tid & 7; float d = 0.f;
                    for (int k = 0; k < 128; k += 4) { const f32x4 qv = *(const LAS f32x4*)(QS + t * 128 + k), kv = *(const LAS f32x4*)(KS + s * 128 + k); d += (qv[0] * kv[0] + qv[1] * kv[1]) + (qv[2] * kv[2] + qv[3] * kv[3]); }
                    SC[64 + tid] = s <= t ? d * __expf(SC[8 + s] - SC[16 + t]) : 0.f;
                } else if (tid < 128) {
                    const int t = (tid - 64) >> 3, part = tid & 7; float d = 0.f;
                    for (int k = 0; k < 16; ++k) d += a.in[5][(size_t)(b * 4 + hd) * 128 + 16 * part + k] * QS[t * 128 + 16 * part + k];
                    d += __shfl_xor(d, 1); d += __shfl_xor(d, 2); d += __shfl_xor(d, 4);
                    if (part == 0) SC[128 + t] = d;
                }
                const int dv = tid >> 2, qt = tid & 3;
                const float* c0 = a.in[4] + ((size_t)(b * 4 + hd) * 128 + dv) * 128 + 32 * qt;
                f32x4 cr[8];
#pragma unroll
                for (int i = 0; i < 8; ++i) cr[i] = *(const f32x4*)(c0 + 4 * i);
                float cq[8];
#pragma unroll
                for (int t = 0; t < 8; ++t) { float d = 0.f;
#pragma unroll
                    for (int i = 0; i < 8; ++i) { const f32x4 qv = *(const LAS f32x4*)(QS + t * 128 + 32 * qt + 4 * i); d += (cr[i][0] * qv[0] + cr[i][1] * qv[1]) + (cr[i][2] * qv[2] + cr[i][3] * qv[3]); }
                    d += __shfl_xor(d, 1); d += __shfl_xor(d, 2); cq[t] = d; }
                __syncthreads();
                const float decay = SC[48];
#pragma unroll
                for (int i = 0; i < 8; ++i) cr[i] = cr[i] * decay;
#pragma unroll
                for (int s = 0; s < 8; ++s) { const float coef = SC[40 + s] * VS[s * 128 + dv];
#pragma unroll
                    for (int i = 0; i < 8; ++i) cr[i] = cr[i] + *(const LAS f32x4*)(KS + s * 128 + 32 * qt + 4 * i) * coef; }
                float* cdst = a.out + O_CS + ((size_t)(b * 4 + hd) * 128 + dv) * 128 + 32 * qt;
#pragma unroll
                for (int i = 0; i < 8; ++i) *(f32x4*)(cdst + 4 * i) = cr[i];
                if (tid < 128) { float nn = decay * a.in[5][(size_t)(b * 4 + hd) * 128 + tid];
#pragma unroll
                    for (int s = 0; s < 8; ++s) nn += SC[40 + s] * KS[s * 128 + tid];
                    a.out[O_NS + (size_t)(b * 4 + hd) * 128 + tid] = nn; }
                if (tid == 0) a.out[O_MS + b * 4 + hd] = SC[49];
#pragma unroll
                for (int t = 0; t < 8; ++t) if ((t >> 1) == qt) {
                    float num = SC[24 + t] * cq[t], den = SC[24 + t] * SC[128 + t];
#pragma unroll
                    for (int s = 0; s < 8; ++s) { const float w = SC[64 + t * 8 + s]; num += w * VS[s * 128 + dv]; den += w; }
                    const float hh = num / fmaxf(fabsf(den), __expf(-SC[32 + t]));
                    const size_t R = NP + 8 * b + t;
                    const float hv = hh * sigmoidf_(bfv(P1[R * P1W + C_MO + hd * 128 + dv]));
                    HM[R * 512 + hd * 128 + dv] = (bf16)f2bf(hv); HB[t * 128 + dv] = hv;
                }
                __syncthreads();
                if (tid < 64) { const int t = tid >> 3, part = tid & 7; float sq = 0.f;
                    for (int k = 0; k < 16; ++k) { const float v = HB[t * 128 + 16 * part + k]; sq += v * v; }
                    sq += __shfl_xor(sq, 1); sq += __shfl_xor(sq, 2); sq += __shfl_xor(sq, 4);
                    if (part == 0) SSM[(size_t)(NP + 8 * b + t) * 4 + hd] = sq; }
            }
        __syncthreads();
    }
    if (MASK & 8) {
        const bf16* AVT = PT + (size_t)R_AVT * MT; bf16* VT4 = (bf16*)(ws + WS_VT4); bf16* VT16 = (bf16*)(ws + WS_VT16);
        for (int it = gw; it < 512 * 16; it += NGW) {
            const int f = it >> 4, t0 = (it & 15) * 1024;
            const bf16* src = AVT + (size_t)f * MT + t0 + 16 * lane;
            const u32x4 w0 = *(const u32x4*)src, w1 = *(const u32x4*)(src + 8);
            unsigned e[16];
            e[0] = w0.x & 0xffffu; e[1] = w0.x >> 16; e[2] = w0.y & 0xffffu; e[3] = w0.y >> 16; e[4] = w0.z & 0xffffu; e[5] = w0.z >> 16; e[6] = w0.w & 0xffffu; e[7] = w0.w >> 16;
            e[8] = w1.x & 0xffffu; e[9] = w1.x >> 16; e[10] = w1.y & 0xffffu; e[11] = w1.y >> 16; e[12] = w1.z & 0xffffu; e[13] = w1.z >> 16; e[14] = w1.w & 0xffffu; e[15] = w1.w >> 16;
            bf16* d16 = VT16 + (size_t)f * 16384 + (t0 >> 4) + lane;
#pragma unroll
            for (int r = 0; r < 16; ++r) d16[r * 1024] = (bf16)e[r];
#pragma unroll
            for (int r = 0; r < 4; ++r) { u32x2 o; o.x = e[r] | (e[4 + r] << 16); o.y = e[8 + r] | (e[12 + r] << 16);
                *(u32x2*)(VT4 + (size_t)f * 16384 + r * 4096 + (t0 >> 2) + 4 * lane) = o; }
        }
    }
}
template <int BR>
__device__ __forceinline__ void pattn_group(const bf16* P1, const bf16* VTB, LAS float* O, LAS float* Mx, LAS float* Ls, int t0, int h, int gi, int i16, int g) {
    constexpr int dil = BR == 0 ? 1 : (BR == 1 ? 4 : 16);
    int r, ql0, mq0;
    if (BR == 0) { r = 0; ql0 = 16 * gi; mq0 = t0 + 16 * gi; }
    else if (BR == 1) { r = gi & 3; ql0 = 64 * (gi >> 2) + r; mq0 = (t0 >> 2) + 16 * (gi >> 2); }
    else { r = gi; ql0 = r; mq0 = t0 >> 4; }
    const bf16* qrow = P1 + (size_t)((mq0 + i16) * dil + r) * P1W + C_AQ + h * 64 + 8 * g;
    const bf16x8 qf0 = ldfrag(qrow), qf1 = ldfrag(qrow + 32);
    f32x4 s[5][2];
#pragma unroll
    for (int kb = 0; kb < 5; ++kb)
#pragma unroll
        for (int hf = 0; hf < 2; ++hf) {
            int mk = mq0 - 144 + 32 * kb + 8 * (i16 >> 2) + (i16 & 3) + 4 * hf; mk = mk < 0 ? 0 : mk;
            const bf16* krow = P1 + (size_t)(mk * dil + r) * P1W + C_AK + h * 64 + 8 * g;
            f32x4 acc = {0.f, 0.f, 0.f, 0.f};
            acc = mfma16(ldfrag(krow), qf0, acc); acc = mfma16(ldfrag(krow + 32), qf1, acc);
            s[kb][hf] = acc;
        }
    float mx = -1e30f;
#pragma unroll
    for (int kb = 0; kb < 5; ++kb)
#pragma unroll
        for (int hf = 0; hf < 2; ++hf)
#pragma unroll
            for (int e = 0; e < 4; ++e) {
                const int c = -144 + 32 * kb + 8 * g + 4 * hf + e, dist = i16 - c;
                const bool ok = dist >= 0 && dist <= 128 && (mq0 + c) >= 0;
                const float v = ok ? s[kb][hf][e] : -1e30f; s[kb][hf][e] = v; mx = fmaxf(mx, v);
            }
    mx = fmaxf(mx, __shfl_xor(mx, 16)); mx = fmaxf(mx, __shfl_xor(mx, 32));
    float l = 0.f;
#pragma unroll
    for (int kb = 0; kb < 5; ++kb)
#pragma unroll
        for (int hf = 0; hf < 2; ++hf)
#pragma unroll
            for (int e = 0; e < 4; ++e) { const float v = s[kb][hf][e]; const float p = v > -1e29f ? __expf(v - mx) : 0.f; s[kb][hf][e] = p; l += p; }
    l += __shfl_xor(l, 16); l += __shfl_xor(l, 32);
    f32x4 ot[4];
#pragma unroll
    for (int dt = 0; dt < 4; ++dt) ot[dt] = (f32x4){0.f, 0.f, 0.f, 0.f};
#pragma unroll
    for (int kb = 0; kb < 5; ++kb) {
        const bf16x8 pf = pack8(s[kb][0], s[kb][1]);
        int m0 = mq0 - 144 + 32 * kb + 8 * g; m0 = m0 < 0 ? 0 : m0;
#pragma unroll
        for (int dt = 0; dt < 4; ++dt) {
            const int f = h * 64 + 16 * dt + i16;
            const bf16* vrow = BR == 0 ? VTB + (size_t)f * MT + m0 : (BR == 1 ? VTB + (size_t)f * 16384 + r * 4096 + m0 : VTB + (size_t)f * 16384 + r * 1024 + m0);
            ot[dt] = mfma16(ldfrag(vrow), pf, ot[dt]);
        }
    }
    const int ql = ql0 + dil * i16;
    LAS float* orow = O + ql * 68 + 4 * g;
    if (BR == 0) {
#pragma unroll
        for (int dt = 0; dt < 4; ++dt) *(LAS f32x4*)(orow + 16 * dt) = ot[dt];
        if (g == 0) { Mx[ql] = mx; Ls[ql] = l; }
    } else {
        const float Mo = Mx[ql], Lo = Ls[ql], Mn = fmaxf(Mo, mx), fo = __expf(Mo - Mn), fn = __expf(mx - Mn);
#pragma unroll
        for (int dt = 0; dt < 4; ++dt) { const f32x4 v = *(const LAS f32x4*)(orow + 16 * dt); *(LAS f32x4*)(orow + 16 * dt) = v * fo + ot[dt] * fn; }
        if (g == 0) { Mx[ql] = Mn; Ls[ql] = Lo * fo + l * fn; }
    }
}
template <int BR>
__device__ __forceinline__ void pattn_pair(const bf16* P1, const bf16* VTB, LAS float* O, LAS float* Mx, LAS float* Ls, int t0, int h, int pi, int i16, int g) {
    constexpr int dil = BR == 0 ? 1 : 4;
    int r, ql0, mq0;
    if (BR == 0) { r = 0; ql0 = 32 * pi; mq0 = t0 + 32 * pi; }
    else { r = pi & 3; ql0 = 128 * (pi >> 2) + r; mq0 = (t0 >> 2) + 32 * (pi >> 2); }
    bf16x8 qf[2][2];
#pragma unroll
    for (int qt = 0; qt < 2; ++qt) { const bf16* qrow = P1 + (size_t)((mq0 + 16 * qt + i16) * dil + r) * P1W + C_AQ + h * 64 + 8 * g; qf[qt][0] = ldfrag(qrow); qf[qt][1] = ldfrag(qrow + 32); }
    float mrun[2] = {-1e30f, -1e30f}, lrun[2] = {0.f, 0.f};
    f32x4 ot[2][4];
#pragma unroll
    for (int qt = 0; qt < 2; ++qt)
#pragma unroll
        for (int dt = 0; dt < 4; ++dt) ot[qt][dt] = (f32x4){0.f, 0.f, 0.f, 0.f};
    bf16x8 kf[2][2][2], vf[2][4];
#define PP_LOAD(set, kb) do { _Pragma("unroll") for (int hf_ = 0; hf_ < 2; ++hf_) { int mk_ = mq0 - 128 + 32 * (kb) + 8 * (i16 >> 2) + (i16 & 3) + 4 * hf_; mk_ = mk_ < 0 ? 0 : mk_; \
            const bf16* krow_ = P1 + (size_t)(mk_ * dil + r) * P1W + C_AK + h * 64 + 8 * g; kf[set][hf_][0] = ldfrag(krow_); kf[set][hf_][1] = ldfrag(krow_ + 32); } \
        int m0_ = mq0 - 128 + 32 * (kb) + 8 * g; m0_ = m0_ < 0 ? 0 : m0_; \
        _Pragma("unroll") for (int dt_ = 0; dt_ < 4; ++dt_) { const int f_ = h * 64 + 16 * dt_ + i16; vf[set][dt_] = ldfrag(BR == 0 ? VTB + (size_t)f_ * MT + m0_ : VTB + (size_t)f_ * 16384 + r * 4096 + m0_); } } while (0)
#define PP_BLOCK(set, kb) do { f32x4 s[2][2]; \
        _Pragma("unroll") for (int hf = 0; hf < 2; ++hf) _Pragma("unroll") for (int qt = 0; qt < 2; ++qt) { f32x4 acc = {0.f, 0.f, 0.f, 0.f}; \
            acc = mfma16(kf[set][hf][0], qf[qt][0], acc); acc = mfma16(kf[set][hf][1], qf[qt][1], acc); s[hf][qt] = acc; } \
        _Pragma("unroll") for (int qt = 0; qt < 2; ++qt) { float mx = -1e30f; \
            _Pragma("unroll") for (int hf = 0; hf < 2; ++hf) _Pragma("unroll") for (int e = 0; e < 4; ++e) { const int c = -128 + 32 * (kb) + 8 * g + 4 * hf + e, dist = 16 * qt + i16 - c; \
                const bool ok = dist >= 0 && dist <= 128 && (mq0 + c) >= 0; const float v = ok ? s[hf][qt][e] : -1e30f; s[hf][qt][e] = v; mx = fmaxf(mx, v); } \
            mx = fmaxf(mx, __shfl_xor(mx, 16)); mx = fmaxf(mx, __shfl_xor(mx, 32)); \
            const float mn = fmaxf(mrun[qt], mx), fo = __expf(mrun[qt] - mn); float l = 0.f; \
            _Pragma("unroll") for (int hf = 0; hf < 2; ++hf) _Pragma("unroll") for (int e = 0; e < 4; ++e) { const float v = s[hf][qt][e]; const float p = v > -1e29f ? __expf(v - mn) : 0.f; s[hf][qt][e] = p; l += p; } \
            lrun[qt] = lrun[qt] * fo + l; mrun[qt] = mn; const bf16x8 pf = pack8(s[0][qt], s[1][qt]); \
            _Pragma("unroll") for (int dt = 0; dt < 4; ++dt) { ot[qt][dt] = ot[qt][dt] * fo; ot[qt][dt] = mfma16(vf[set][dt], pf, ot[qt][dt]); } } } while (0)
    PP_LOAD(0, 0);
#pragma unroll 1
    for (int kb = 0; kb < 4; kb += 2) {
        PP_LOAD(1, kb + 1); PP_BLOCK(0, kb); __builtin_amdgcn_sched_barrier(0);
        PP_LOAD(0, kb + 2); PP_BLOCK(1, kb + 1); __builtin_amdgcn_sched_barrier(0);
    }
    PP_BLOCK(0, 4);
#undef PP_BLOCK
#undef PP_LOAD
#pragma unroll
    for (int qt = 0; qt < 2; ++qt) {
        float l = lrun[qt]; l += __shfl_xor(l, 16); l += __shfl_xor(l, 32);
        const float mx = mrun[qt];
        const int ql = ql0 + dil * (16 * qt + i16);
        LAS float* orow = O + ql * 68 + 4 * g;
        if (BR == 0) {
#pragma unroll
            for (int dt = 0; dt < 4; ++dt) *(LAS f32x4*)(orow + 16 * dt) = ot[qt][dt];
            if (g == 0) { Mx[ql] = mx; Ls[ql] = l; }
        } else {
            const float Mo = Mx[ql], Lo = Ls[ql], Mn = fmaxf(Mo, mx), fo = __expf(Mo - Mn), fn = __expf(mx - Mn);
#pragma unroll
            for (int dt = 0; dt < 4; ++dt) { const f32x4 v = *(const LAS f32x4*)(orow + 16 * dt); *(LAS f32x4*)(orow + 16 * dt) = v * fo + ot[qt][dt] * fn; }
            if (g == 0) { Mx[ql] = Mn; Ls[ql] = Lo * fo + l * fn; }
        }
    }
}
__device__ __forceinline__ void phase4(const Args& a, LAS unsigned char* lds, int tid, int wave, int lane, int vcu, int G) {
    unsigned char* ws = a.ws;
    const bf16* P1 = (const bf16*)(ws + WS_P1); const bf16* PT = (const bf16*)(ws + WS_PT);
    const bf16* VT4 = (const bf16*)(ws + WS_VT4); const bf16* VT16 = (const bf16*)(ws + WS_VT16);
    bf16* ATT = (bf16*)(ws + WS_ATT);
    const int i16 = lane & 15, g = lane >> 4;
    LAS float* O = (LAS float*)lds; LAS float* Mx = O + 256 * 68; LAS float* Ls = Mx + 256;
    for (int u = vcu; u < 256 + 512; u += G) {
        if (u < 256) {
            LAS float* DEC = (LAS float*)lds; LAS float* SCL = DEC + 128;
            const float* CH = (const float*)(ws + WS_CH); float* MPREV = (float*)(ws + WS_CH) + 2048;
            const int hd = u >> 6;
            __syncthreads();
            if (wave == 0) {
                const int c0 = 2 * lane; const float b0 = CH[c0 * 4 + hd], a0 = b0 + CH[1024 + c0 * 4 + hd], b1 = CH[(c0 + 1) * 4 + hd], a1 = b1 + CH[1024 + (c0 + 1) * 4 + hd];
                float pa = fmaxf(a1, b1 + a0), pb = b0 + b1;
#pragma unroll
                for (int o = 1; o < 64; o <<= 1) { const float qa = __shfl_up(pa, o), qb = __shfl_up(pb, o); if (lane >= o) { pa = fmaxf(pa, pb + qa); pb = pb + qb; } }
                const float mend = fmaxf(pa, pb);
                float mprev0 = __shfl_up(mend, 1); if (lane == 0) mprev0 = 0.f;
                const float mmid = fmaxf(a0, b0 + mprev0);
                DEC[c0] = __expf(b0 + mprev0 - mmid); SCL[c0] = __expf(a0 - mmid); DEC[c0 + 1] = __expf(b1 + mmid - mend); SCL[c0 + 1] = __expf(a1 - mend);
                if ((u & 63) == 0) { MPREV[c0 * 4 + hd] = mprev0; MPREV[(c0 + 1) * 4 + hd] = mmid; if (lane == 63) a.out[O_MP + hd] = mend; }
            }
            __syncthreads();
            const float* DC = (const float*)(ws + WS_DC); bf16* CPREV = (bf16*)(ws + WS_CPREV);
            {
                const int seg = tid >> 7, el = tid & 127; const size_t e0 = (size_t)u * 256 + 2 * el;
                LAS float* CAR = SCL + 128;
                LAS f32x2* LL = (LAS f32x2*)(lds + 8192) + tid;
                f32x2 C = {0.f, 0.f}; float P = 1.f;
#pragma unroll 1
                for (int hb = 0; hb < 2; ++hb) {
                    f32x2 d[16];
#pragma unroll
                    for (int x = 0; x < 16; ++x) d[x] = *(const f32x2*)(DC + (size_t)(32 * seg + 16 * hb + x) * 65536 + e0);
#pragma unroll
                    for (int x = 0; x < 16; ++x) { const int c = 32 * seg + 16 * hb + x; C = C * DEC[c] + d[x] * SCL[c]; P *= DEC[c]; LL[(16 * hb + x) * 512] = C; }
                }
                CAR[(seg * 128 + el) * 3] = C[0]; CAR[(seg * 128 + el) * 3 + 1] = C[1]; CAR[(seg * 128 + el) * 3 + 2] = P;
                __syncthreads();
                f32x2 carry = {0.f, 0.f};
                for (int s2 = 0; s2 < seg; ++s2) { const LAS float* cp = CAR + (s2 * 128 + el) * 3; carry[0] = cp[0] + cp[2] * carry[0]; carry[1] = cp[1] + cp[2] * carry[1]; }
                f32x2 prev = carry; float qd = 1.f;
#pragma unroll 8
                for (int x = 0; x < 32; ++x) { const int c = 32 * seg + x; *(unsigned*)(CPREV + (size_t)c * 65536 + e0) = pk2(prev[0], prev[1]); qd *= DEC[c]; prev = LL[x * 512] + carry * qd; }
                if (seg == 3) *(f32x2*)(a.out + O_CP + e0) = prev;
            }
            if ((u & 63) == 0 && tid < 128) { const int dk = tid;
                const float* DN = (const float*)(ws + WS_DN); float* NPREV = (float*)(ws + WS_NPREV); float n = 0.f;
                for (int c0 = 0; c0 < 128; c0 += 16) { float dn[16];
#pragma unroll
                    for (int x = 0; x < 16; ++x) dn[x] = DN[(size_t)((c0 + x) * 4 + hd) * 128 + dk];
#pragma unroll
                    for (int x = 0; x < 16; ++x) { NPREV[(size_t)((c0 + x) * 4 + hd) * 128 + dk] = n; n = n * DEC[c0 + x] + dn[x] * SCL[c0 + x]; } }
                a.out[O_NP + hd * 128 + dk] = n;
            }
            __syncthreads();
            continue;
        }
        const int au = u - 256; const int h = G == 256 ? (au & 255) >> 5 : au & 7, pb = G == 256 ? 32 * (au >> 8) + (au & 31) : au >> 3, t0 = 256 * pb;
        __syncthreads();
        pattn_pair<0>(P1, PT + (size_t)R_AVT * MT, O, Mx, Ls, t0, h, wave, i16, g);
        __syncthreads();
        pattn_pair<1>(P1, VT4, O, Mx, Ls, t0, h, wave, i16, g);
        __syncthreads();
#pragma unroll
        for (int gg = 0; gg < 2; ++gg) pattn_group<2>(P1, VT16, O, Mx, Ls, t0, h, wave + 8 * gg, i16, g);
        __syncthreads();
        {
            const int ql = tid >> 1, hf = tid & 1; const float inv = 1.f / Ls[ql];
            const LAS float* orow = O + ql * 68 + 32 * hf;
            bf16* dst = ATT + (size_t)(t0 + ql) * 512 + h * 64 + 32 * hf;
            float sq = 0.f;
#pragma unroll
            for (int i = 0; i < 4; ++i) { const f32x4 x = *(const LAS f32x4*)(orow + 8 * i) * inv, y = *(const LAS f32x4*)(orow + 8 * i + 4) * inv; *(u32x4*)(dst + 8 * i) = __builtin_bit_cast(u32x4, pack8(x, y));
                sq += (x[0] * x[0] + x[1] * x[1]) + (x[2] * x[2] + x[3] * x[3]) + (y[0] * y[0] + y[1] * y[1]) + (y[2] * y[2] + y[3] * y[3]); }
            sq += __shfl_xor(sq, 1);
            if (hf == 0) ((float*)(ws + WS_SSA))[(size_t)(t0 + ql) * 8 + h] = sq;
        }
    }
    __syncthreads();
}
__device__ __forceinline__ void phase5(const Args& a, LAS unsigned char* lds, int tid, int wave, int lane, int vcu, int G, int pmode) {
    unsigned char* ws = a.ws;
    const bf16* P1 = (const bf16*)(ws + WS_P1); const bf16* PT = (const bf16*)(ws + WS_PT); const bf16* CPREV = (const bf16*)(ws + WS_CPREV);
    const float* NPREV = (const float*)(ws + WS_NPREV); const float* MPREV = (const float*)(ws + WS_CH) + 2048;
    const float* BS = (const float*)(ws + WS_BS); const float* CMB = (const float*)(ws + WS_CMB); const float* IG = (const float*)(ws + WS_IG);
    bf16* HM = pmode ? (bf16*)(ws + WS_QP) : (bf16*)(ws + WS_HM); float* SSM = pmode ? (float*)(ws + WS_QP + 32 * MiB) : (float*)(ws + WS_SSM);
    const int i16 = lane & 15, g = lane >> 4;
    LAS unsigned char* LK = lds; LAS unsigned char* LV = lds + 34816; LAS unsigned char* LC = lds + 69632;
    LAS float* LB = (LAS float*)(lds + 104448);
    for (int u = vcu; u < 512; u += G) {
        const int c = u >> 2, hd = u & 3, tg = wave, tl = 16 * tg + i16; const size_t t = (size_t)128 * c + tl;
        __syncthreads();
        if (!(pmode & 2)) for (int x = tid; x < 3 * 128 * 16; x += NTHREADS) {
            const int mat = x >> 11, row = (x >> 4) & 127, ch = x & 15;
            const bf16* src = mat == 0 ? P1 + ((size_t)128 * c + row) * P1W + C_MK + hd * 128 + 8 * ch
                            : mat == 1 ? PT + (size_t)(R_MVT + hd * 128 + row) * MT + 128 * c + 8 * ch
                                       : CPREV + ((size_t)(c * 4 + hd) * 128 + row) * 128 + 8 * ch;
            *(LAS u32x4*)(lds + mat * 34816 + row * 272 + 16 * ch) = *(const u32x4*)src;
        }
        if (tid < 128) LB[tid] = BS[((size_t)128 * c + tid) * 4 + hd];
        const float mprev = MPREV[c * 4 + hd], bmax = fmaxf(mprev, CMB[t * 4 + hd]), aint = __expf(mprev - bmax), m_t = (IG[t * 4 + hd] - BS[t * 4 + hd]) + bmax;
        bf16x8 qf[4];
#pragma unroll
        for (int ks = 0; ks < 4; ++ks) qf[ks] = ldfrag(P1 + t * P1W + C_MQ + hd * 128 + 32 * ks + 8 * g);
        u32x2 mo[8];
#pragma unroll
        for (int d = 0; d < 8; ++d) mo[d] = *(const u32x2*)(P1 + t * P1W + C_MO + hd * 128 + 16 * d + 4 * g);
        __syncthreads();
        f32x4 an[8], ac[8];
#pragma unroll
        for (int d = 0; d < 8; ++d) { an[d] = (f32x4){0.f, 0.f, 0.f, 0.f}; ac[d] = an[d]; }
        float nq = 0.f;
#pragma unroll 2
        for (int ks = 0; ks < ((pmode & 4) ? 0 : 4); ++ks) {
#pragma unroll
            for (int d = 0; d < 8; ++d) ac[d] = mfma16(*(const LAS bf16x8*)(LC + (16 * d + i16) * 272 + 64 * ks + 16 * g), qf[ks], ac[d]);
            const u32x4 qw = __builtin_bit_cast(u32x4, qf[ks]); const float* np = NPREV + (size_t)(c * 4 + hd) * 128 + 32 * ks + 8 * g;
            const f32x4 n0 = *(const f32x4*)np, n1 = *(const f32x4*)(np + 4);
            nq += (bf_lo(qw.x) * n0[0] + bf_hi(qw.x) * n0[1]) + (bf_lo(qw.y) * n0[2] + bf_hi(qw.y) * n0[3]) + (bf_lo(qw.z) * n1[0] + bf_hi(qw.z) * n1[1]) + (bf_lo(qw.w) * n1[2] + bf_hi(qw.w) * n1[3]);
        }
        float dsum = 0.f;
        const int nkb = (pmode & 4) ? 0 : (tg >> 1) + 1;
        for (int kb = 0; kb < nkb; ++kb) {
            f32x4 p[2];
#pragma unroll
            for (int hf = 0; hf < 2; ++hf) {
                const int s = 32 * kb + 8 * (i16 >> 2) + (i16 & 3) + 4 * hf;
                f32x4 acc = {0.f, 0.f, 0.f, 0.f};
#pragma unroll
                for (int ks = 0; ks < 4; ++ks) acc = mfma16(*(const LAS bf16x8*)(LK + s * 272 + 64 * ks + 16 * g), qf[ks], acc);
                const f32x4 b4 = *(const LAS f32x4*)(LB + 32 * kb + 8 * g + 4 * hf);
#pragma unroll
                for (int e = 0; e < 4; ++e) { const int sl = 32 * kb + 8 * g + 4 * hf + e; const float w = sl <= tl ? __expf(b4[e] - bmax) : 0.f; const float pv = acc[e] * w; p[hf][e] = pv; dsum += pv; }
            }
            const bf16x8 pf = pack8(p[0], p[1]);
#pragma unroll
            for (int d = 0; d < 8; ++d) an[d] = mfma16(*(const LAS bf16x8*)(LV + (16 * d + i16) * 272 + 64 * kb + 16 * g), pf, an[d]);
        }
        nq += __shfl_xor(nq, 16); nq += __shfl_xor(nq, 32);
        dsum += __shfl_xor(dsum, 16); dsum += __shfl_xor(dsum, 32);
        const float den = dsum + aint * nq, inv = 1.f / fmaxf(fabsf(den), __expf(-m_t));
        float ssq = 0.f;
        LAS unsigned char* LO = lds + 104960 + wave * (16 * 264);
#pragma unroll
        for (int d = 0; d < ((pmode & 8) ? 0 : 8); ++d) {
            const f32x4 hv = (an[d] + ac[d] * aint) * inv;
            float h0 = hv[0], h1 = hv[1], h2 = hv[2], h3 = hv[3];
            if (!(pmode & 16)) { h0 *= sigmoidf_(bf_lo(mo[d].x)); h1 *= sigmoidf_(bf_hi(mo[d].x)); h2 *= sigmoidf_(bf_lo(mo[d].y)); h3 *= sigmoidf_(bf_hi(mo[d].y)); }
            ssq += (h0 * h0 + h1 * h1) + (h2 * h2 + h3 * h3);
            u32x2 o; o.x = pk2(h0, h1); o.y = pk2(h2, h3); *(LAS u32x2*)(LO + i16 * 264 + (16 * d + 4 * g) * 2) = o;
        }
        if (!(pmode & 40)) {
#pragma unroll
            for (int j = 0; j < 4; ++j) { const int tk = (lane >> 4) + 4 * j, ch = lane & 15;
                const u32x2 lo2 = *(const LAS u32x2*)(LO + tk * 264 + 16 * ch), hi2 = *(const LAS u32x2*)(LO + tk * 264 + 16 * ch + 8);
                u32x4 w; w.x = lo2.x; w.y = lo2.y; w.z = hi2.x; w.w = hi2.y;
                *(u32x4*)(HM + ((size_t)128 * c + 16 * tg + tk) * 512 + hd * 128 + 8 * ch) = w; }
        }
        ssq += __shfl_xor(ssq, 16); ssq += __shfl_xor(ssq, 32);
        if (g == 0) SSM[t * 4 + hd] = ssq;
    }
    __syncthreads();
}
template <int MODE>
__device__ __forceinline__ void mini_gemm(const Args& a, LAS unsigned char* lds, int tid, int wave, int lane, int tile) {
    constexpr int NC = MODE == 0 ? 64 : 128, NTW = NC / 32;
    constexpr int BUFB = (64 + NC) * 272;
    unsigned char* ws = a.ws;
    const int i16 = lane & 15, g = lane >> 4, rt = wave & 3, ch = wave >> 2;
    const int rb = tile >> 4, cb = tile & 15;
    const size_t row0 = (size_t)NP + 64 * rb;
    const int col0 = cb * NC;
    const bf16* Asrc0 = MODE == 0 ? (const bf16*)(ws + WS_ATT) : (const bf16*)(ws + WS_H);
    const bf16* Asrc1 = MODE == 0 ? (const bf16*)(ws + WS_HM) : (const bf16*)(ws + WS_H);
    const bf16* Bsrc0 = MODE == 0 ? (const bf16*)(ws + WS_WOUT) : (const bf16*)(ws + WS_WPQ);
    const bf16* Bsrc1 = MODE == 0 ? (const bf16*)(ws + WS_WOUT) + (size_t)1024 * 512 : (const bf16*)(ws + WS_WPQ);
    constexpr int LDA = MODE == 0 ? 512 : 1024;
    constexpr int NCH = (64 + NC) * 16 / NTHREADS;
    u32x4 pre[NCH];
#define MG_FETCH(c) do { _Pragma("unroll") for (int x_ = 0; x_ < NCH; ++x_) { const int id_ = tid + x_ * NTHREADS, r_ = id_ >> 4, p_ = id_ & 15; \
        const int kof_ = MODE == 0 ? 128 * ((c) & 3) : 128 * (c); const bool hi_ = MODE == 0 && (c) >= 4; \
        const bf16* s_ = r_ < 64 ? (hi_ ? Asrc1 : Asrc0) + (row0 + r_) * LDA + kof_ + 8 * p_ : (hi_ ? Bsrc1 : Bsrc0) + (size_t)(col0 + r_ - 64) * LDA + kof_ + 8 * p_; \
        pre[x_] = *(const u32x4*)s_; } } while (0)
#define MG_STORE(buf) do { _Pragma("unroll") for (int x_ = 0; x_ < NCH; ++x_) { const int id_ = tid + x_ * NTHREADS, r_ = id_ >> 4, p_ = id_ & 15; \
        *(LAS u32x4*)(lds + (buf) * BUFB + r_ * 272 + 16 * p_) = pre[x_]; } } while (0)
    f32x4 acc[2][NTW];
#pragma unroll
    for (int h = 0; h < 2; ++h)
#pragma unroll
        for (int n = 0; n < NTW; ++n) acc[h][n] = (f32x4){0.f, 0.f, 0.f, 0.f};
    __syncthreads();
    MG_FETCH(0); MG_STORE(0);
    __syncthreads();
#pragma unroll 1
    for (int c = 0; c < 8; ++c) {
        if (c < 7) MG_FETCH(c + 1);
        const LAS unsigned char* B0 = lds + (c & 1) * BUFB;
        const int hsel = (MODE == 0 && c >= 4) ? 1 : 0;
#pragma unroll
        for (int ks = 0; ks < 4; ++ks) {
            const bf16x8 tf = *(const LAS bf16x8*)(B0 + (16 * rt + i16) * 272 + 64 * ks + 16 * g);
#pragma unroll
            for (int n = 0; n < NTW; ++n) {
                const bf16x8 wf = *(const LAS bf16x8*)(B0 + (64 + ch * (NC / 2) + 16 * n + i16) * 272 + 64 * ks + 16 * g);
                if (hsel) acc[1][n] = mfma16(wf, tf, acc[1][n]); else acc[0][n] = mfma16(wf, tf, acc[0][n]);
            }
        }
        if (c < 7) MG_STORE((c + 1) & 1);
        __syncthreads();
    }
#undef MG_FETCH
#undef MG_STORE
    const size_t r = row0 + 16 * rt + i16;
    if (MODE == 0) {
        const float* SSA = (const float*)(ws + WS_SSA) + r * 8; const float* SSM = (const float*)(ws + WS_SSM) + r * 4;
        const f32x4 s0 = *(const f32x4*)SSA, s1 = *(const f32x4*)(SSA + 4), s2 = *(const f32x4*)SSM;
        const float ra = 1.0f / sqrtf(((s0[0] + s0[1]) + (s0[2] + s0[3]) + (s1[0] + s1[1]) + (s1[2] + s1[3])) * (1.f / 512.f) + EPS);
        const float rm = 1.0f / sqrtf(((s2[0] + s2[1]) + (s2[2] + s2[3])) * (1.f / 512.f) + EPS);
        const int brow = 1 + (int)((r - NP) >> 3);
        const float* gt = (const float*)(ws + WS_MOD) + (size_t)brow * 6144 + 2048;
        const float* xrow = a.in[1] + (r - NP) * DM; float* x1 = (float*)(ws + WS_X1) + r * DM;
#pragma unroll
        for (int n = 0; n < NTW; ++n) { const int col = col0 + ch * (NC / 2) + 16 * n + 4 * g;
            *(f32x4*)(x1 + col) = *(const f32x4*)(xrow + col) + *(const f32x4*)(gt + col) * (acc[0][n] * ra + acc[1][n] * rm); }
    } else {
        bf16* QP = (bf16*)(ws + WS_QP) + r * 2048;
#pragma unroll
        for (int n = 0; n < NTW; ++n) { const int col = col0 + ch * (NC / 2) + 16 * n + 4 * g; const f32x4 v = acc[0][n];
            u32x2 o; o.x = pk2(v[0], v[1]); o.y = pk2(v[2], v[3]); *(u32x2*)(QP + col) = o; }
    }
    __syncthreads();
}
__device__ __forceinline__ int f2key(float f) { const int b = __float_as_int(f); return b ^ ((b >> 31) & 0x7fffffff); }
__device__ __forceinline__ float key2f(int k) { return __int_as_float(k ^ ((k >> 31) & 0x7fffffff)); }
template <int N> __device__ __forceinline__ void merge_desc(int (&k)[N]) {
#pragma unroll
    for (int st = N >> 1; st > 0; st >>= 1)
#pragma unroll
        for (int i = 0; i < N; ++i) { const int j = i ^ st; if (j > i) { const int hi = max(k[i], k[j]), lo = min(k[i], k[j]); k[i] = hi; k[j] = lo; } }
}
template <int N> __device__ __forceinline__ void sort_desc(int (&k)[N]) {
#pragma unroll
    for (int sz = 2; sz <= N; sz <<= 1)
#pragma unroll
        for (int st = sz >> 1; st > 0; st >>= 1)
#pragma unroll
            for (int i = 0; i < N; ++i) { const int j = i ^ st; if (j > i) { const bool desc = (i & sz) == 0 || sz == N; const int hi = max(k[i], k[j]), lo = min(k[i], k[j]); k[i] = desc ? hi : lo; k[j] = desc ? lo : hi; } }
}
template <int N> __device__ __forceinline__ void merge_desc_p(int (&k)[N], int (&p)[N]) {
#pragma unroll
    for (int st = N >> 1; st > 0; st >>= 1)
#pragma unroll
        for (int i = 0; i < N; ++i) { const int j = i ^ st; if (j > i) { const bool sw = k[j] > k[i]; const int ki = sw ? k[j] : k[i], kj = sw ? k[i] : k[j], pi = sw ? p[j] : p[i], pj = sw ? p[i] : p[j]; k[i] = ki; k[j] = kj; p[i] = pi; p[j] = pj; } }
}
template <int N> __device__ __forceinline__ void sort_desc_p(int (&k)[N], int (&p)[N]) {
#pragma unroll
    for (int sz = 2; sz <= N; sz <<= 1)
#pragma unroll
        for (int st = sz >> 1; st > 0; st >>= 1)
#pragma unroll
            for (int i = 0; i < N; ++i) { const int j = i ^ st; if (j > i) { const bool desc = (i & sz) == 0 || sz == N; const bool sw = desc ? (k[j] > k[i]) : (k[j] < k[i]);
                const int ki = sw ? k[j] : k[i], kj = sw ? k[i] : k[j], pi = sw ? p[j] : p[i], pj = sw ? p[i] : p[j]; k[i] = ki; k[j] = kj; p[i] = pi; p[j] = pj; } }
}
__device__ __forceinline__ void side_top16(const LAS unsigned char* KL, const bf16* QP, size_t T0, int h, int side, int i16, int g, int (&top)[16]) {
    f32x4 acc[8];
#pragma unroll
    for (int n = 0; n < 8; ++n) acc[n] = (f32x4){0.f, 0.f, 0.f, 0.f};
    const bf16* qrow = QP + (T0 + i16) * 2048 + h * 256 + side * 128 + 8 * g;
    const LAS unsigned char* krow = KL + side * 34816 + i16 * 272 + 16 * g;
#pragma unroll
    for (int ks = 0; ks < 4; ++ks) { const bf16x8 qf = ldfrag(qrow + 32 * ks);
#pragma unroll
        for (int n = 0; n < 8; ++n) acc[n] = mfma16(*(const LAS bf16x8*)(krow + n * (16 * 272) + 64 * ks), qf, acc[n]); }
    int ka[16], kb[16];
#pragma unroll
    for (int n = 0; n < 4; ++n)
#pragma unroll
        for (int e = 0; e < 4; ++e) { ka[n * 4 + e] = (f2key(acc[n][e]) & ~127) | (16 * n + 4 * g + e); kb[n * 4 + e] = (f2key(acc[n + 4][e]) & ~127) | (16 * (n + 4) + 4 * g + e); }
    sort_desc<16>(ka); sort_desc<16>(kb);
#pragma unroll
    for (int i = 0; i < 16; ++i) top[i] = max(ka[i], kb[15 - i]);
    merge_desc<16>(top);
#pragma unroll
    for (int o = 16; o <= 32; o <<= 1) {
        int oth[16];
#pragma unroll
        for (int i = 0; i < 16; ++i) oth[i] = __shfl_xor(top[15 - i], o);
#pragma unroll
        for (int i = 0; i < 16; ++i) top[i] = max(top[i], oth[i]);
        merge_desc<16>(top);
    }
}
__host__ __device__ constexpr int cand_off(int i) { return i == 0 ? 0 : i == 1 ? 16 : i == 2 ? 24 : i == 3 ? 29 : i == 4 ? 33 : i == 5 ? 36 : i == 6 ? 38 : i == 7 ? 40 : 42 + (i - 8); }
__host__ __device__ constexpr int cand_cnt(int i) { return 16 / (i + 1); }
__device__ __forceinline__ float gelu_erf(float x) { return 0.5f * x * (1.f + erff(x * 0.70710678118654752f)); }
__device__ __forceinline__ void phase9(const Args& a, LAS unsigned char* lds, int tid, int wave, int lane, int vcu, int G) {
    unsigned char* ws = a.ws;
    const bf16* KEYS = (const bf16*)(ws + WS_KEYS); const bf16* QP = (const bf16*)(ws + WS_QP); const bf16* U16 = (const bf16*)(ws + WS_U); const bf16* V16 = (const bf16*)(ws + WS_V);
    const float* X1 = (const float*)(ws + WS_X1); const float* mod = (const float*)(ws + WS_MOD);
    int* SEL_E = (int*)(ws + WS_SELE); float* SEL_G = (float*)(ws + WS_SELG);
    const int i16 = lane & 15, g = lane >> 4;
    LAS unsigned char* KL = lds + 16384;
    for (int u = vcu; u < 8 * (MT / 128); u += G) {
        const int h = u & 7; const size_t T0 = (size_t)(u >> 3) * 128 + 16 * wave;
        __syncthreads();
        for (int c = tid; c < 2 * 128 * 16; c += NTHREADS) { const int row = c >> 4, ch = c & 15;
            *(LAS u32x4*)(KL + (row >> 7) * 34816 + (row & 127) * 272 + 16 * ch) = *(const u32x4*)(KEYS + ((size_t)h * 256 + row) * 128 + 8 * ch); }
        __syncthreads();
        {
            int va[16], vb[16];
            side_top16(KL, QP, T0, h, 0, i16, g, va); __builtin_amdgcn_sched_barrier(0);
            side_top16(KL, QP, T0, h, 1, i16, g, vb); __builtin_amdgcn_sched_barrier(0);
#define CAND_GROUP(dst, lo_) do { _Pragma("unroll") for (int x_ = 0; x_ < 16; ++x_) dst[x_] = (int)0x80000000; \
            _Pragma("unroll") for (int i = 0; i < 16; ++i) _Pragma("unroll") for (int j = 0; j < 16; ++j) if (j < cand_cnt(i) && cand_off(i) + j >= (lo_) && cand_off(i) + j < (lo_) + 16) \
                dst[(cand_off(i) + j) & 15] = (f2key(key2f(va[i] & ~127) + key2f(vb[j] & ~127)) & ~255) | (i * 16 + j); } while (0)
            int k0[16];
            { int k1[16];
              CAND_GROUP(k0, 0); sort_desc<16>(k0); __builtin_amdgcn_sched_barrier(0);
              CAND_GROUP(k1, 16); sort_desc<16>(k1); __builtin_amdgcn_sched_barrier(0);
#pragma unroll
              for (int i = 0; i < 16; ++i) k0[i] = max(k0[i], k1[15 - i]);
              merge_desc<16>(k0); __builtin_amdgcn_sched_barrier(0); }
            { int k2[16];
              { int k3[16];
                CAND_GROUP(k2, 32); sort_desc<16>(k2); __builtin_amdgcn_sched_barrier(0);
                CAND_GROUP(k3, 48); sort_desc<16>(k3); __builtin_amdgcn_sched_barrier(0);
#pragma unroll
                for (int i = 0; i < 16; ++i) k2[i] = max(k2[i], k3[15 - i]);
                merge_desc<16>(k2); __builtin_amdgcn_sched_barrier(0); }
#pragma unroll
              for (int i = 0; i < 16; ++i) k0[i] = max(k0[i], k2[15 - i]);
              merge_desc<16>(k0); __builtin_amdgcn_sched_barrier(0); }
            int p0[16];
            {
                LAS unsigned char* LK = lds + tid * 32;
                u32x4 wa, wb;
#pragma unroll
                for (int q = 0; q < 4; ++q) { wa[q] = (va[4 * q] & 127) | ((va[4 * q + 1] & 127) << 8) | ((va[4 * q + 2] & 127) << 16) | ((va[4 * q + 3] & 127) << 24);
                                              wb[q] = (vb[4 * q] & 127) | ((vb[4 * q + 1] & 127) << 8) | ((vb[4 * q + 2] & 127) << 16) | ((vb[4 * q + 3] & 127) << 24); }
                *(LAS u32x4*)LK = wa; *(LAS u32x4*)(LK + 16) = wb;
#pragma unroll
                for (int r = 0; r < 16; ++r) { const int ci = (k0[r] >> 4) & 15, cj = k0[r] & 15; p0[r] = ((int)LK[ci] << 7) | (int)LK[16 + cj]; }
            }
            const float mx = key2f(k0[0] & ~255); float ex[16], sum = 0.f;
#pragma unroll
            for (int i = 0; i < 16; ++i) { ex[i] = __expf(key2f(k0[i] & ~255) - mx); sum += ex[i]; }
            const float inv = 1.f / sum;
            if (g == 0) {
#pragma unroll
                for (int i = 0; i < 16; ++i) { SEL_E[(T0 + i16) * 128 + h * 16 + i] = p0[i]; SEL_G[(T0 + i16) * 128 + h * 16 + i] = ex[i] * inv; }
            }
        }
    }
    if (G == 256) { if (vcu >= 64) prep_tables(a, lane, (vcu - 64) * NWAVES + wave, 192 * NWAVES, 2048, 8192); }
    else prep_tables(a, lane, vcu * NWAVES + wave, G * NWAVES, 2048, 8192);
}
#define NRANGE 32
#define GTK 3
#define NB 4
__device__ __forceinline__ float b2f(unsigned w, int b) { return (float)(int)(signed char)(w >> (8 * b)); }
__device__ __forceinline__ int dpp_isum63(int v) {
    v += __builtin_amdgcn_update_dpp(0, v, 0xB1, 0xF, 0xF, true);
    v += __builtin_amdgcn_update_dpp(0, v, 0x4E, 0xF, 0xF, true);
    v += __builtin_amdgcn_update_dpp(0, v, 0x141, 0xF, 0xF, true);
    v += __builtin_amdgcn_update_dpp(0, v, 0x140, 0xF, 0xF, true);
    v += __builtin_amdgcn_update_dpp(0, v, 0x142, 0xA, 0xF, false);
    v += __builtin_amdgcn_update_dpp(0, v, 0x143, 0xC, 0xF, false);
    return __builtin_amdgcn_readlane(v, 63);
}
__device__ __forceinline__ float gelu_as(float v) {
    const float av = fabsf(v), t = __builtin_amdgcn_rcpf(av * 0.2316418882f + 1.0f);
    float q = t * 0.5307027145f + (-0.7265760135f); q = q * t + 0.7107068705f; q = q * t + (-0.142248368f); q = q * t + 0.127414796f; q = q * t;
    const float e = __builtin_amdgcn_exp2f((v * v) * (-0.72134752044f)), m = v * (q * e);
    return v < 0.f ? m : v - m;
}
struct PickBuf { u32x4 uq[NB], vq[NB]; float gt, su, sv; };
#define P10_LOAD(buf, tk, k0) do { int ev_[NB]; \
        _Pragma("unroll") for (int x_ = 0; x_ < NB; ++x_) ev_[x_] = (int)PE[(tk) * 128 + (k0) + x_]; \
        { const int em_ = (int)PE[(tk) * 128 + (k0) + (lane & 3)] & emask; buf.gt = PG[(tk) * 128 + (k0) + (lane & 3)]; buf.su = SCU[em_]; buf.sv = SCV[em_]; } \
        _Pragma("unroll") for (int x_ = 0; x_ < NB; ++x_) { const int e_ = __builtin_amdgcn_readfirstlane(ev_[x_]) & emask; \
            buf.uq[x_] = *(const u32x4*)(U8 + (size_t)e_ * DM + 16 * lane); buf.vq[x_] = *(const u32x4*)(V8 + (size_t)e_ * DM + 16 * lane); } } while (0)
#define DPPI(v, ctrl) __builtin_amdgcn_update_dpp(0, (v), (ctrl), 0xF, 0xF, true)
#ifdef PROBE_VALU
#define P10_EXTRA(va_, tk) { const float cz_ = cf_ * zero_; y[tk][4 * e_] += cz_ * b2f(va_, 0); y[tk][4 * e_ + 1] += cz_ * b2f(va_, 1); y[tk][4 * e_ + 2] += cz_ * b2f(va_, 2); y[tk][4 * e_ + 3] += cz_ * b2f(va_, 3); }
#else
#define P10_EXTRA(va_, tk)
#endif
#define P10_COMP(buf, tk) do { int a_[NB]; \
        _Pragma("unroll") for (int x_ = 0; x_ < NB; ++x_) { a_[x_] = 0; \
            _Pragma("unroll") for (int e_ = 0; e_ < 4; ++e_) { const unsigned ha_ = hq[tk][e_], ua_ = buf.uq[x_][e_]; a_[x_] = __builtin_amdgcn_sdot4((int)ha_, (int)ua_, a_[x_], false); } } \
        const bool b0_ = (lane & 1) != 0, b1_ = (lane & 2) != 0; \
        const int r01_ = (b0_ ? a_[1] : a_[0]) + DPPI(b0_ ? a_[0] : a_[1], 0xB1), r23_ = (b0_ ? a_[3] : a_[2]) + DPPI(b0_ ? a_[2] : a_[3], 0xB1); \
        int r_ = (b1_ ? r23_ : r01_) + DPPI(b1_ ? r01_ : r23_, 0x4E); \
        r_ += DPPI(r_, 0x124); r_ += DPPI(r_, 0x128); r_ += __shfl_xor(r_, 16); r_ += __shfl_xor(r_, 32); \
        const float cfv_ = buf.gt * gelu_as((float)r_ * (sh[tk] * buf.su)) * buf.sv; \
        _Pragma("unroll") for (int x_ = 0; x_ < NB; ++x_) { const float cf_ = __builtin_bit_cast(float, __builtin_amdgcn_readlane(__builtin_bit_cast(int, cfv_), x_)); \
            _Pragma("unroll") for (int e_ = 0; e_ < 4; ++e_) { const unsigned va_ = buf.vq[x_][e_]; \
                y[tk][4 * e_] += cf_ * b2f(va_, 0); y[tk][4 * e_ + 1] += cf_ * b2f(va_, 1); y[tk][4 * e_ + 2] += cf_ * b2f(va_, 2); y[tk][4 * e_ + 3] += cf_ * b2f(va_, 3); P10_EXTRA(va_, tk) } } } while (0)
#define P10_LOADU(buf, tk, k0) do { int ev_[NB]; \
        _Pragma("unroll") for (int x_ = 0; x_ < NB; ++x_) ev_[x_] = (int)PE[(tk) * 128 + (k0) + x_]; \
        { const int em_ = (int)PE[(tk) * 128 + (k0) + (lane & 3)] & emask; buf.gt = PG[(tk) * 128 + (k0) + (lane & 3)]; buf.su = SCU[em_]; buf.sv = SCV[em_]; } \
        _Pragma("unroll") for (int x_ = 0; x_ < NB; ++x_) { const int e_ = __builtin_amdgcn_readfirstlane(ev_[x_]) & emask; \
            buf.uq[x_] = *(const u32x4*)(U8 + (size_t)e_ * DM + 16 * lane); } } while (0)
#define P10_COMPU(buf, tk, k0) do { int a_[NB]; \
        _Pragma("unroll") for (int x_ = 0; x_ < NB; ++x_) { a_[x_] = 0; \
            _Pragma("unroll") for (int e_ = 0; e_ < 4; ++e_) { const unsigned ha_ = hq[tk][e_], ua_ = buf.uq[x_][e_]; a_[x_] = __builtin_amdgcn_sdot4((int)ha_, (int)ua_, a_[x_], false); } } \
        const bool b0_ = (lane & 1) != 0, b1_ = (lane & 2) != 0; \
        const int r01_ = (b0_ ? a_[1] : a_[0]) + DPPI(b0_ ? a_[0] : a_[1], 0xB1), r23_ = (b0_ ? a_[3] : a_[2]) + DPPI(b0_ ? a_[2] : a_[3], 0xB1); \
        int r_ = (b1_ ? r23_ : r01_) + DPPI(b1_ ? r01_ : r23_, 0x4E); \
        r_ += DPPI(r_, 0x124); r_ += DPPI(r_, 0x128); r_ += __shfl_xor(r_, 16); r_ += __shfl_xor(r_, 32); \
        const float cfv_ = buf.gt * gelu_as((float)r_ * (sh[tk] * buf.su)) * buf.sv; \
        if (lane < 4) PG[(tk) * 128 + (k0) + lane] = cfv_; } while (0)
#define P10_LOADV(buf, tk, k0) do { int ev_[NB]; \
        _Pragma("unroll") for (int x_ = 0; x_ < NB; ++x_) ev_[x_] = (int)PE[(tk) * 128 + (k0) + x_]; \
        buf.gt = PG[(tk) * 128 + (k0) + (lane & 3)]; \
        _Pragma("unroll") for (int x_ = 0; x_ < NB; ++x_) { const int e_ = __builtin_amdgcn_readfirstlane(ev_[x_]) & emask; \
            buf.vq[x_] = *(const u32x4*)(V8 + (size_t)e_ * DM + 16 * lane); } } while (0)
#define P10_COMPV(buf, tk) do { \
        _Pragma("unroll") for (int x_ = 0; x_ < NB; ++x_) { const float cf_ = __builtin_bit_cast(float, __builtin_amdgcn_readlane(__builtin_bit_cast(int, buf.gt), x_)); \
            _Pragma("unroll") for (int e_ = 0; e_ < 4; ++e_) { const unsigned va_ = buf.vq[x_][e_]; \
                y[tk][4 * e_] += cf_ * b2f(va_, 0); y[tk][4 * e_ + 1] += cf_ * b2f(va_, 1); y[tk][4 * e_ + 2] += cf_ * b2f(va_, 2); y[tk][4 * e_ + 3] += cf_ * b2f(va_, 3); } } } while (0)
#define NSPL 2
#define GL (64 / NSPL)
#define CW (1024 / NSPL)
struct PickBuf2 { u32x4 q[4]; float gt, su, sv, cf[4]; int pd; };
#define P10_LOADU2(buf, tk, k0, h) do { \
        _Pragma("unroll") for (int x_ = 0; x_ < 4; ++x_) { const int e_ = (int)PE[(tk) * 128 + (k0) + NSPL * x_ + gi] & emask; \
            buf.q[x_] = *(const u32x4*)(U8 + (size_t)e_ * DM + CW * (h) + 16 * lq); } \
        { const int pi_ = (tk) * 128 + (k0) + NSPL * (lane & 3) + gi; if ((h) > 0) buf.pd = PD[pi_]; \
          if ((h) == NSPL - 1) { const int em_ = (int)PE[pi_] & emask; buf.gt = PG[pi_]; buf.su = SCU[em_]; buf.sv = SCV[em_]; } } } while (0)
#define P10_COMPU2(buf, tk, k0, h) do { int a_[4]; \
        _Pragma("unroll") for (int x_ = 0; x_ < 4; ++x_) { a_[x_] = 0; \
            _Pragma("unroll") for (int e_ = 0; e_ < 4; ++e_) { const unsigned ha_ = hqh[tk][h][e_], ua_ = buf.q[x_][e_]; a_[x_] = __builtin_amdgcn_sdot4((int)ha_, (int)ua_, a_[x_], false); } } \
        const bool b0_ = (lane & 1) != 0, b1_ = (lane & 2) != 0; \
        const int r01_ = (b0_ ? a_[1] : a_[0]) + DPPI(b0_ ? a_[0] : a_[1], 0xB1), r23_ = (b0_ ? a_[3] : a_[2]) + DPPI(b0_ ? a_[2] : a_[3], 0xB1); \
        int r_ = (b1_ ? r23_ : r01_) + DPPI(b1_ ? r01_ : r23_, 0x4E); \
        r_ += DPPI(r_, 0x124); r_ += DPPI(r_, 0x128); if (GL >= 32) r_ += __shfl_xor(r_, 16); \
        if ((h) > 0) r_ += buf.pd; \
        const int pi_ = (tk) * 128 + (k0) + NSPL * (lane & 3) + gi; \
        if ((h) < NSPL - 1) { if ((lq & ~3) == 0) PD[pi_] = r_; } \
        else { const float cfv_ = buf.gt * gelu_as((float)r_ * (sh[tk] * buf.su)) * buf.sv; if ((lq & ~3) == 0) PG[pi_] = cfv_; } } while (0)
#define P10_LOADV2(buf, tk, k0, h) do { \
        _Pragma("unroll") for (int x_ = 0; x_ < 4; ++x_) { const int e_ = (int)PE[(tk) * 128 + (k0) + NSPL * x_ + gi] & emask; buf.cf[x_] = PG[(tk) * 128 + (k0) + NSPL * x_ + gi]; \
            buf.q[x_] = *(const u32x4*)(V8 + (size_t)e_ * DM + CW * (h) + 16 * lq); } } while (0)
#define P10_COMPV2(buf, tk, Y) do { \
        _Pragma("unroll") for (int x_ = 0; x_ < 4; ++x_) { const float cf_ = buf.cf[x_]; \
            _Pragma("unroll") for (int e_ = 0; e_ < 4; ++e_) { const unsigned va_ = buf.q[x_][e_]; \
                Y[tk][4 * e_] += cf_ * b2f(va_, 0); Y[tk][4 * e_ + 1] += cf_ * b2f(va_, 1); Y[tk][4 * e_ + 2] += cf_ * b2f(va_, 2); Y[tk][4 * e_ + 3] += cf_ * b2f(va_, 3); } } } while (0)
#define KB_ (4 * NSPL)
#define P10_SWEEPU(h) do { PickBuf2 A, B, C, A1, B1, C1; \
        P10_LOADU2(A, 0, 0, h); P10_LOADU2(B, 1, 0, h); P10_LOADU2(C, 2, 0, h); P10_LOADU2(A1, 0, KB_, h); P10_LOADU2(B1, 1, KB_, h); P10_LOADU2(C1, 2, KB_, h); \
        for (int k = 0; k < 128 - 2 * KB_; k += 2 * KB_) { \
            SB_; P10_COMPU2(A, 0, k, h); SB_; P10_LOADU2(A, 0, k + 2 * KB_, h); \
            SB_; P10_COMPU2(B, 1, k, h); SB_; P10_LOADU2(B, 1, k + 2 * KB_, h); \
            SB_; P10_COMPU2(C, 2, k, h); SB_; P10_LOADU2(C, 2, k + 2 * KB_, h); \
            SB_; P10_COMPU2(A1, 0, k + KB_, h); SB_; P10_LOADU2(A1, 0, k + 3 * KB_, h); \
            SB_; P10_COMPU2(B1, 1, k + KB_, h); SB_; P10_LOADU2(B1, 1, k + 3 * KB_, h); \
            SB_; P10_COMPU2(C1, 2, k + KB_, h); SB_; P10_LOADU2(C1, 2, k + 3 * KB_, h); } \
        SB_; P10_COMPU2(A, 0, 128 - 2 * KB_, h); SB_; P10_COMPU2(B, 1, 128 - 2 * KB_, h); SB_; P10_COMPU2(C, 2, 128 - 2 * KB_, h); \
        SB_; P10_COMPU2(A1, 0, 128 - KB_, h); SB_; P10_COMPU2(B1, 1, 128 - KB_, h); SB_; P10_COMPU2(C1, 2, 128 - KB_, h); SB_; } while (0)
#define P10_SWEEPV(h, Y) do { { PickBuf2 A, B, C; \
        P10_LOADV2(A, 0, 0, h); P10_LOADV2(B, 1, 0, h); P10_LOADV2(C, 2, 0, h); \
        for (int k = 0; k < 128 - KB_; k += KB_) { \
            SB_; P10_COMPV2(A, 0, Y); SB_; P10_LOADV2(A, 0, k + KB_, h); \
            SB_; P10_COMPV2(B, 1, Y); SB_; P10_LOADV2(B, 1, k + KB_, h); \
            SB_; P10_COMPV2(C, 2, Y); SB_; P10_LOADV2(C, 2, k + KB_, h); } \
        SB_; P10_COMPV2(A, 0, Y); SB_; P10_COMPV2(B, 1, Y); SB_; P10_COMPV2(C, 2, Y); SB_; } \
        _Pragma("unroll") for (int tk_ = 0; tk_ < GTK; ++tk_) { \
            _Pragma("unroll") for (int q_ = 0; q_ < 4; ++q_) { f32x4 s4_; \
                _Pragma("unroll") for (int e_ = 0; e_ < 4; ++e_) { float v_ = Y[tk_][4 * q_ + e_]; if (NSPL >= 4) v_ += __shfl_xor(v_, 16); v_ += __shfl_xor(v_, 32); s4_[e_] = v_; Y[tk_][4 * q_ + e_] = 0.f; } \
                if (gi == (h)) *(LAS f32x4*)(YS + (tk_ * 64 + lane) * 16 + 4 * q_) = s4_; } } } while (0)
__device__ __forceinline__ void phase10(const Args& a, LAS unsigned char* lds, int tid, int wave, int lane, int vcu, int G, int emask, bool probe) {
    unsigned char* ws = a.ws;
    const unsigned char* U8 = (const unsigned char*)(ws + WS_U); const unsigned char* V8 = (const unsigned char*)(ws + WS_V);
    const float* SCU = (const float*)(ws + WS_CH) + 65536; const float* SCV = (const float*)(ws + WS_CH) + 131072;
    const float* X1 = (const float*)(ws + WS_X1); const float* mod = (const float*)(ws + WS_MOD);
    const int* SEL_E = (const int*)(ws + WS_SELE); const float* SEL_G = (const float*)(ws + WS_SELG);
    const int gw = vcu * NWAVES + wave, NGW = G * NWAVES;
    LAS unsigned short* PE = (LAS unsigned short*)(lds + wave * 4096);
    LAS float* PG = (LAS float*)(lds + wave * 4096 + 1024);
    LAS int* PD = (LAS int*)(lds + wave * 4096 + 2560);
    LAS float* YS = (LAS float*)(lds + 32768 + wave * 12288);
    const int gi = lane / GL, lq = lane % GL;
    const int c0 = 16 * lane;
#ifdef PROBE_VALU
    const float zero_ = (float)a.ph_lo;
#endif
    const int nrounds = G == 256 ? 3 : (MT + GTK * NGW - 1) / (GTK * NGW);
    for (int rd = 0; rd < nrounds; ++rd) {
        u32x4 hq[GTK]; float sh[GTK];
#pragma unroll
        for (int tk = 0; tk < GTK; ++tk) {
            const int slot = GTK * rd + tk;
            const size_t R = G == 256 ? ((slot < 8 || (slot == 8 && wave < 4)) ? (size_t)68 * vcu + (slot < 8 ? wave + 8 * slot : 64 + wave) : (size_t)MT) : (size_t)gw + (size_t)slot * NGW;
            hq[tk] = (u32x4){0u, 0u, 0u, 0u}; sh[tk] = 0.f;
            if (R < MT) {
                const int brow = R < NP ? 0 : 1 + (int)((R - NP) >> 3);
                const float* mrow = mod + (size_t)brow * 6144;
                float x1v[16];
#pragma unroll
                for (int q = 0; q < 4; ++q) { const f32x4 t4 = *(const f32x4*)(X1 + R * DM + c0 + 4 * q);
#pragma unroll
                    for (int e = 0; e < 4; ++e) x1v[4 * q + e] = t4[e]; }
                float ss = 0.f;
#pragma unroll
                for (int e = 0; e < 16; ++e) ss += x1v[e] * x1v[e];
                const float rstd = 1.0f / sqrtf(wave_sum(ss) * (1.f / DM) + EPS);
                float h2[16], am = 0.f;
#pragma unroll
                for (int e = 0; e < 16; ++e) { const int c = c0 + e; h2[e] = x1v[e] * rstd * a.in[16][c] * (1.f + mrow[4096 + c]) + mrow[3072 + c]; am = fmaxf(am, fabsf(h2[e])); }
#pragma unroll
                for (int o = 1; o < 64; o <<= 1) am = fmaxf(am, __shfl_xor(am, o));
                const float inv = am > 0.f ? 127.f / am : 0.f; sh[tk] = am * (1.f / 127.f);
#pragma unroll
                for (int q = 0; q < 4; ++q) { unsigned pk = 0;
#pragma unroll
                    for (int e = 0; e < 4; ++e) pk |= ((unsigned)(int)rintf(h2[4 * q + e] * inv) & 0xffu) << (8 * e);
                    hq[tk][q] = pk; }
                const int e0 = SEL_E[R * 128 + 2 * lane], e1 = SEL_E[R * 128 + 2 * lane + 1]; const float g0 = SEL_G[R * 128 + 2 * lane], g1 = SEL_G[R * 128 + 2 * lane + 1];
                const int r0 = e0 >> 9, r1 = e1 >> 9; int pos0 = 0, pos1 = 0, off = 0;
                const unsigned long long lt = (1ull << lane) - 1ull;
                for (int r = 0; r < NRANGE; ++r) {
                    const unsigned long long m0 = __ballot(r0 == r), m1 = __ballot(r1 == r);
                    if (r0 == r) pos0 = off + __popcll(m0 & lt);
                    if (r1 == r) pos1 = off + __popcll(m0) + __popcll(m1 & lt);
                    off += __popcll(m0) + __popcll(m1);
                }
                PE[tk * 128 + pos0] = (unsigned short)e0; PE[tk * 128 + pos1] = (unsigned short)e1; PG[tk * 128 + pos0] = g0; PG[tk * 128 + pos1] = g1;
            } else { PE[tk * 128 + 2 * lane] = 0; PE[tk * 128 + 2 * lane + 1] = 0; PG[tk * 128 + 2 * lane] = 0.f; PG[tk * 128 + 2 * lane + 1] = 0.f; }
        }
#define SB_ __builtin_amdgcn_sched_barrier(0)
        u32x4 hqh[GTK][NSPL];
#pragma unroll
        for (int tk = 0; tk < GTK; ++tk)
#pragma unroll
            for (int h = 0; h < NSPL; ++h)
#pragma unroll
                for (int e = 0; e < 4; ++e) hqh[tk][h][e] = (unsigned)__shfl((int)hq[tk][e], GL * h + lq);
        P10_SWEEPU(0); P10_SWEEPU(1);
#if NSPL == 4
        P10_SWEEPU(2); P10_SWEEPU(3);
#endif
        float y[GTK][16];
#pragma unroll
        for (int tk = 0; tk < GTK; ++tk)
#pragma unroll
            for (int e = 0; e < 16; ++e) y[tk][e] = 0.f;
        P10_SWEEPV(0, y); P10_SWEEPV(1, y);
#if NSPL == 4
        P10_SWEEPV(2, y); P10_SWEEPV(3, y);
#endif
#pragma unroll
        for (int tk = 0; tk < GTK; ++tk) {
#pragma unroll
            for (int q = 0; q < 4; ++q) { const f32x4 s4 = *(const LAS f32x4*)(YS + (tk * 64 + lane) * 16 + 4 * q);
#pragma unroll
                for (int e = 0; e < 4; ++e) y[tk][4 * q + e] = s4[e]; } }
#pragma unroll
        for (int tk = 0; tk < GTK; ++tk) {
            const int slot = GTK * rd + tk;
            const size_t R = G == 256 ? ((slot < 8 || (slot == 8 && wave < 4)) ? (size_t)68 * vcu + (slot < 8 ? wave + 8 * slot : 64 + wave) : (size_t)MT) : (size_t)gw + (size_t)slot * NGW;
            if (R < MT) {
                const int brow = R < NP ? 0 : 1 + (int)((R - NP) >> 3);
                const float* mrow = mod + (size_t)brow * 6144;
                float xo[16]; float s2 = 0.f;
#pragma unroll
                for (int q = 0; q < 4; ++q) { const f32x4 t4 = *(const f32x4*)(X1 + R * DM + c0 + 4 * q), g4 = *(const f32x4*)(mrow + 5120 + c0 + 4 * q);
#pragma unroll
                    for (int e = 0; e < 4; ++e) { xo[4 * q + e] = t4[e] + g4[e] * y[tk][4 * q + e]; s2 += xo[4 * q + e] * xo[4 * q + e]; } }
                const float r2 = 1.0f / sqrtf(wave_sum(s2) * (1.f / DM) + EPS);
                float* dst = probe ? (float*)(ws + WS_QP) + R * DM : (R < NP ? a.out + O_YP + R * DM : a.out + O_YS + (R - NP) * DM);
#pragma unroll
                for (int q = 0; q < 4; ++q) { const f32x4 gf = *(const f32x4*)(a.in[22] + c0 + 4 * q); f32x4 o;
#pragma unroll
                    for (int e = 0; e < 4; ++e) o[e] = xo[4 * q + e] * r2 * gf[e];
                    *(f32x4*)(dst + c0 + 4 * q) = o; }
            }
        }
    }
}
__global__ void __launch_bounds__(NTHREADS, 2) hymba_fwd(Args args) {
    extern __shared__ __attribute__((aligned(16))) unsigned char lds_raw[];
    LAS unsigned char* lds = (LAS unsigned char*)lds_raw;
    const int tid = threadIdx.x, lane = tid & 63, wave = __builtin_amdgcn_readfirstlane(tid >> 6);
    const int G = gridDim.x; const int bx = blockIdx.x; const int vcu = (G % 8 == 0) ? (bx % 8) * (G / 8) + bx / 8 : bx;
    for (int u = tid; u < (LDS_BYTES - LDSCTL_OFF) / 4; u += NTHREADS) ((LAS unsigned*)(lds + LDSCTL_OFF))[u] = 0u;
    __syncthreads();
    const int lo = args.ph_lo, hi = args.ph_hi;
    XcdBarrier bar; bar.bar = (unsigned*)(args.ws + WS_CTL) + CW_BAR; bar.x = 0; bar.st = nullptr;
    if (hi - lo > 1) bar = xcd_barrier_post((unsigned*)(args.ws + WS_CTL) + CW_BAR, (volatile LAS unsigned*)(lds + LDSCTL_OFF + 64));
#ifdef ONLY_PHASE
#define IN(k) ((k) == ONLY_PHASE)
#else
#define IN(k) (lo <= (k) && (k) < hi)
#endif
#define SEAM(k) do { if (IN(k) && IN((k) + 1)) xcd_barrier(bar); } while (0)
#ifndef PROBE_PHASE
#define PROBE_PHASE -1
#endif
#define NREP(k) ((k) == PROBE_PHASE ? 2 : 1)
#ifndef PROBE_P3MASK
#define PROBE_P3MASK 15
#endif
#ifndef PROBE_P5MODE
#define PROBE_P5MODE 0
#endif
#ifndef PROBE_P0MASK
#define PROBE_P0MASK 15
#endif
#ifndef PROBE_GMODE
#define PROBE_GMODE 0
#endif
    if (IN(0)) for (int rep_ = 0; rep_ < NREP(0); ++rep_) { if (rep_) xcd_barrier(bar); phase0(args, lds, tid, wave, lane, vcu, G, rep_ ? PROBE_P0MASK : 15); } SEAM(0);
    if (IN(1)) for (int rep_ = 0; rep_ < NREP(1); ++rep_) { if (rep_) xcd_barrier(bar); phase_norm<true>(args, lds, tid, wave, lane, vcu, G); } SEAM(1);
    if (IN(2)) for (int rep_ = 0; rep_ < NREP(2); ++rep_) { if (rep_) xcd_barrier(bar);
        unsigned char* ws = args.ws;
        { pg8::Gemm gm{(const pg8::bf16_t*)(ws + WS_H), (const pg8::bf16_t*)(ws + WS_WIN), MT, 2560, DM}; pg8::StaticOrder S; S.init(MT, 2560, G, bx);
          EpiStd E{(bf16*)(ws + WS_P1), (const float*)(ws + WS_ROPE), args.out + O_KP, args.out + O_KS};
          pg8::gemm_phase<EpiStd, pg8::StaticOrder, true, true>(lds, gm, S, E); }
        __syncthreads();
        { pg8::Gemm gm{(const pg8::bf16_t*)(ws + WS_WIN) + (size_t)2560 * DM, (const pg8::bf16_t*)(ws + WS_H), 1024, MT, DM}; pg8::StaticOrder S; S.init(1024, MT, G, (bx + 88) % G);
          EpiTr E{(bf16*)(ws + WS_PT), args.out + O_VP, args.out + O_VS};
          pg8::gemm_phase<EpiTr, pg8::StaticOrder, true, true>(lds, gm, S, E); }
        __syncthreads();
        if (rep_ == 0 && G == 256 && bx >= 184) { prep_weights_late(args, lds, wave, lane, (bx - 184) * NWAVES + wave, 72 * NWAVES);
            prep_tables(args, lane, (bx - 184) * NWAVES + wave, 72 * NWAVES, 0, 2048); }
        else if (rep_ == 0 && G != 256) { prep_weights_late(args, lds, wave, lane, bx * NWAVES + wave, G * NWAVES); prep_tables(args, lane, bx * NWAVES + wave, G * NWAVES, 0, 2048); }
        __syncthreads();
    } SEAM(2);
    if (IN(3)) for (int rep_ = 0; rep_ < NREP(3); ++rep_) { if (rep_) xcd_barrier(bar); if (rep_ == 0) phase3<15>(args, lds, tid, wave, lane, vcu, G); else phase3<PROBE_P3MASK>(args, lds, tid, wave, lane, vcu, G); } SEAM(3);
    if (IN(4)) for (int rep_ = 0; rep_ < NREP(4); ++rep_) { if (rep_) xcd_barrier(bar); phase4(args, lds, tid, wave, lane, vcu, G); } SEAM(4);
    if (IN(5)) for (int rep_ = 0; rep_ < NREP(5); ++rep_) { if (rep_) xcd_barrier(bar); phase5(args, lds, tid, wave, lane, vcu, G, rep_ ? PROBE_P5MODE : 0); } SEAM(5);
    if (IN(6)) for (int rep_ = 0; rep_ < NREP(6); ++rep_) { if (rep_) xcd_barrier(bar);
        unsigned char* ws = args.ws;
        { pg8::Gemm gm{(const pg8::bf16_t*)(ws + WS_ATT), (const pg8::bf16_t*)(ws + WS_WOUT), NP, DM, 512, (const pg8::bf16_t*)(ws + WS_HM), (const pg8::bf16_t*)(ws + WS_WOUT) + (size_t)1024 * 512};
          pg8::PairOrder S; S.S.init(NP, DM, G, bx);
          EpiX1P E{args.in[0], args.in[1], (const float*)(ws + WS_MOD), (const float*)(ws + WS_SSA), (const float*)(ws + WS_SSM), (float*)(ws + WS_X1)};
          pg8::gemm_phase<EpiX1P, pg8::PairOrder, true, true>(lds, gm, S, E); }
        __syncthreads();
        for (int t = vcu; t < 256; t += G) mini_gemm<0>(args, lds, tid, wave, lane, t);
    } SEAM(6);
    if (IN(7)) for (int rep_ = 0; rep_ < NREP(7); ++rep_) { if (rep_) xcd_barrier(bar); phase_norm<false>(args, lds, tid, wave, lane, vcu, G); } SEAM(7);
    if (IN(8)) for (int rep_ = 0; rep_ < NREP(8); ++rep_) { if (rep_) xcd_barrier(bar);
        unsigned char* ws = args.ws;
        pg8::Gemm gm{(const pg8::bf16_t*)(ws + WS_H), (const pg8::bf16_t*)(ws + WS_WPQ), NP, 2048, DM}; pg8::StaticOrder S; S.init(NP, 2048, G, bx);
        pg8::EpiBf16<0> E{(pg8::bf16_t*)(ws + WS_QP), 2048, nullptr, 0, 0, 1.f};
        pg8::gemm_phase<pg8::EpiBf16<0>, pg8::StaticOrder, true, true>(lds, gm, S, E);
        __syncthreads();
        for (int t = vcu; t < 256; t += G) mini_gemm<1>(args, lds, tid, wave, lane, t);
    } SEAM(8);
    if (IN(9)) for (int rep_ = 0; rep_ < NREP(9); ++rep_) { if (rep_) xcd_barrier(bar); phase9(args, lds, tid, wave, lane, vcu, G); } SEAM(9);
    if (IN(10)) for (int rep_ = 0; rep_ < NREP(10); ++rep_) { if (rep_) xcd_barrier(bar); phase10(args, lds, tid, wave, lane, vcu, G, (rep_ && PROBE_GMODE) ? PROBE_GMODE : 0x3fff, rep_ && PROBE_GMODE); }
#undef IN
#undef SEAM
}

extern "C" void kernel_launch(void* const* d_in, const int* in_sizes, int n_in, void* d_out, int out_size, void* d_ws, size_t ws_size, hipStream_t stream) {
    static int grid = 0;
    if (grid == 0) {
        if (n_in != 23 || out_size != (int)O_END || ws_size < WS_END) { fprintf(stderr, "kernel_launch: unexpected shapes (n_in %d, out %d, ws %zu); nothing launched\n", n_in, out_size, ws_size); grid = -1; return; }
        int dev = 0, cus = 0, per_cu = 0;
        if (hipGetDevice(&dev) != hipSuccess || hipDeviceGetAttribute(&cus, hipDeviceAttributeMultiprocessorCount, dev) != hipSuccess) { grid = -1; return; }
        if (hipFuncSetAttribute((const void*)hymba_fwd, hipFuncAttributeMaxDynamicSharedMemorySize, LDS_BYTES) != hipSuccess) { fprintf(stderr, "kernel_launch: hipFuncSetAttribute failed\n"); grid = -1; return; }
        if (hipOccupancyMaxActiveBlocksPerMultiprocessor(&per_cu, (const void*)hymba_fwd, NTHREADS, LDS_BYTES) != hipSuccess || per_cu < 1) { fprintf(stderr, "kernel_launch: occupancy query says %d blocks per CU\n", per_cu); }
        (void)hipGetLastError();
        grid = cus;
    }
    if (grid < 0) return;
    (void)hipMemsetAsync((char*)d_ws + WS_CTL, 0, CTL_ZERO_BYTES, stream);
    Args a{};
    for (int i = 0; i < 23; ++i) a.in[i] = (const float*)d_in[i];
    a.out = (float*)d_out; a.ws = (unsigned char*)d_ws;
#if MK_ONE_LAUNCH
    a.ph_lo = 0; a.ph_hi = NPH;
    hipLaunchKernelGGL(hymba_fwd, dim3(grid), dim3(NTHREADS), LDS_BYTES, stream, a);
#else
    for (int p = 0; p < NPH; ++p) { a.ph_lo = p; a.ph_hi = p + 1; hipLaunchKernelGGL(hymba_fwd, dim3(grid), dim3(NTHREADS), LDS_BYTES, stream, a); }
#endif
}
```

Before: 1.266 ms.

## Rework PEER retrieval sweeps, top-k merge, key reuse, and phase-3 ordering

Several independent edits. The control zeroing region shrinks, and odd CUs run the phase-3 sub-phases in swapped order to spread load. PEER key tiles are reloaded only when the head changes and queries are preloaded into registers. The per-lane candidate sort now splits groups across lanes and merges with cross-lane shuffles. The phase-10 U/V sweeps are hard-coded to a two-way split with a shallower prefetch buffer and fewer expert ranges. These changes target redundant LDS loads, barriers and serial sorting work, at the cost of different register pressure and less latency hiding in the sweeps.

```diff
diff --git a/kernel.hip b/kernel.hip
--- a/kernel.hip
+++ b/kernel.hip
@@ -20,7 +20,7 @@
 constexpr int C_AQ = 0, C_AK = 512, C_MQ = 1024, C_MO = 1536, C_MK = 2048;
 constexpr int R_MVT = 0, R_AVT = 512;
 constexpr size_t MiB = 1u << 20;
-constexpr size_t WS_CTL = 0, CTL_ZERO_BYTES = 1 * MiB;
+constexpr size_t WS_CTL = 0, CTL_ZERO_BYTES = 32 * 1024;
 constexpr size_t WS_MOD = 1 * MiB, WS_ROPE = 5 * MiB, WS_IG = 7 * MiB, WS_LF = 8 * MiB, WS_BS = 9 * MiB, WS_CMB = 10 * MiB, WS_CH = 11 * MiB;
 constexpr size_t WS_WIN = 12 * MiB, WS_WOUT = 20 * MiB, WS_WPQ = 22 * MiB, WS_KEYS = 26 * MiB, WS_U = 27 * MiB, WS_V = 59 * MiB;
 constexpr size_t WS_H = 91 * MiB, WS_P1 = 125 * MiB, WS_PT = 210 * MiB, WS_VT4 = 261 * MiB, WS_VT16 = 277 * MiB, WS_ATT = 293 * MiB, WS_HMS = 310 * MiB;
@@ -646,7 +646,10 @@
     const float* IG = (const float*)(ws + WS_IG); const float* LF = (const float*)(ws + WS_LF);
     const int i16 = lane & 15, g = lane >> 4;
     const int gw = vcu * NWAVES + wave, NGW = G * NWAVES;
-    if (MASK & 1) {
+    const bool swap_ = G == 256 && (vcu & 1);
+    for (int s_ = 0; s_ < 2; ++s_) {
+    const bool do_iv = (s_ == 0) != swap_;
+    if ((MASK & 1) && do_iv) {
         bf16* ATT = (bf16*)(ws + WS_ATT);
         LAS float* ST = (LAS float*)lds;
         struct SState { float m, l; f32x4 o; };
@@ -746,7 +749,7 @@
         }
         __syncthreads();
     }
-    if (MASK & 2) {
+    if ((MASK & 2) && !do_iv) {
         LAS float* wl = (LAS float*)lds; LAS unsigned char* LK = lds + 1024;
         float* BS = (float*)(ws + WS_BS); float* CMB = (float*)(ws + WS_CMB); float* CH = (float*)(ws + WS_CH);
         float* DC = (float*)(ws + WS_DC); float* DN = (float*)(ws + WS_DN);
@@ -807,7 +810,7 @@
         }
         __syncthreads();
     }
-    if (MASK & 4) {
+    if ((MASK & 4) && !do_iv) {
         LAS float* QS = (LAS float*)lds; LAS float* KS = QS + 1024; LAS float* VS = KS + 1024; LAS float* SC = VS + 1024;
         bf16* HM = (bf16*)(ws + WS_HM); float* SSM = (float*)(ws + WS_SSM); LAS float* HB = SC + 256;
         for (int ub = vcu; ub < 512; ub += G)
@@ -880,7 +883,7 @@
             }
         __syncthreads();
     }
-    if (MASK & 8) {
+    if ((MASK & 8) && !do_iv) {
         const bf16* AVT = PT + (size_t)R_AVT * MT; bf16* VT4 = (bf16*)(ws + WS_VT4); bf16* VT16 = (bf16*)(ws + WS_VT16);
         for (int it = gw; it < 512 * 16; it += NGW) {
             const int f = it >> 4, t0 = (it & 15) * 1024;
@@ -896,6 +899,7 @@
             for (int r = 0; r < 4; ++r) { u32x2 o; o.x = e[r] | (e[4 + r] << 16); o.y = e[8 + r] | (e[12 + r] << 16);
                 *(u32x2*)(VT4 + (size_t)f * 16384 + r * 4096 + (t0 >> 2) + 4 * lane) = o; }
         }
+    }
     }
 }
 template <int BR>
@@ -1289,16 +1293,15 @@
             for (int i = 0; i < N; ++i) { const int j = i ^ st; if (j > i) { const bool desc = (i & sz) == 0 || sz == N; const bool sw = desc ? (k[j] > k[i]) : (k[j] < k[i]);
                 const int ki = sw ? k[j] : k[i], kj = sw ? k[i] : k[j], pi = sw ? p[j] : p[i], pj = sw ? p[i] : p[j]; k[i] = ki; k[j] = kj; p[i] = pi; p[j] = pj; } }
 }
-__device__ __forceinline__ void side_top16(const LAS unsigned char* KL, const bf16* QP, size_t T0, int h, int side, int i16, int g, int (&top)[16]) {
+__device__ __forceinline__ void side_top16(const LAS unsigned char* KL, const bf16x8 (&qf)[4], int side, int i16, int g, int (&top)[16]) {
     f32x4 acc[8];
 #pragma unroll
     for (int n = 0; n < 8; ++n) acc[n] = (f32x4){0.f, 0.f, 0.f, 0.f};
-    const bf16* qrow = QP + (T0 + i16) * 2048 + h * 256 + side * 128 + 8 * g;
     const LAS unsigned char* krow = KL + side * 34816 + i16 * 272 + 16 * g;
 #pragma unroll
-    for (int ks = 0; ks < 4; ++ks) { const bf16x8 qf = ldfrag(qrow + 32 * ks);
-#pragma unroll
-        for (int n = 0; n < 8; ++n) acc[n] = mfma16(*(const LAS bf16x8*)(krow + n * (16 * 272) + 64 * ks), qf, acc[n]); }
+    for (int ks = 0; ks < 4; ++ks) {
+#pragma unroll
+        for (int n = 0; n < 8; ++n) acc[n] = mfma16(*(const LAS bf16x8*)(krow + n * (16 * 272) + 64 * ks), qf[ks], acc[n]); }
     int ka[16], kb[16];
 #pragma unroll
     for (int n = 0; n < 4; ++n)
@@ -1328,36 +1331,43 @@
     int* SEL_E = (int*)(ws + WS_SELE); float* SEL_G = (float*)(ws + WS_SELG);
     const int i16 = lane & 15, g = lane >> 4;
     LAS unsigned char* KL = lds + 16384;
+    int hprev = -1;
     for (int u = vcu; u < 8 * (MT / 128); u += G) {
         const int h = u & 7; const size_t T0 = (size_t)(u >> 3) * 128 + 16 * wave;
-        __syncthreads();
-        for (int c = tid; c < 2 * 128 * 16; c += NTHREADS) { const int row = c >> 4, ch = c & 15;
-            *(LAS u32x4*)(KL + (row >> 7) * 34816 + (row & 127) * 272 + 16 * ch) = *(const u32x4*)(KEYS + ((size_t)h * 256 + row) * 128 + 8 * ch); }
-        __syncthreads();
+        bf16x8 qa[4], qb[4];
+        { const bf16* qrow = QP + (T0 + i16) * 2048 + h * 256 + 8 * g;
+#pragma unroll
+          for (int ks = 0; ks < 4; ++ks) { qa[ks] = ldfrag(qrow + 32 * ks); qb[ks] = ldfrag(qrow + 128 + 32 * ks); } }
+        if (h != hprev) {
+            __syncthreads();
+            for (int c = tid; c < 2 * 128 * 16; c += NTHREADS) { const int row = c >> 4, ch = c & 15;
+                *(LAS u32x4*)(KL + (row >> 7) * 34816 + (row & 127) * 272 + 16 * ch) = *(const u32x4*)(KEYS + ((size_t)h * 256 + row) * 128 + 8 * ch); }
+            __syncthreads();
+            hprev = h;
+        }
         {
             int va[16], vb[16];
-            side_top16(KL, QP, T0, h, 0, i16, g, va); __builtin_amdgcn_sched_barrier(0);
-            side_top16(KL, QP, T0, h, 1, i16, g, vb); __builtin_amdgcn_sched_barrier(0);
+            side_top16(KL, qa, 0, i16, g, va); __builtin_amdgcn_sched_barrier(0);
+            side_top16(KL, qb, 1, i16, g, vb); __builtin_amdgcn_sched_barrier(0);
 #define CAND_GROUP(dst, lo_) do { _Pragma("unroll") for (int x_ = 0; x_ < 16; ++x_) dst[x_] = (int)0x80000000; \
             _Pragma("unroll") for (int i = 0; i < 16; ++i) _Pragma("unroll") for (int j = 0; j < 16; ++j) if (j < cand_cnt(i) && cand_off(i) + j >= (lo_) && cand_off(i) + j < (lo_) + 16) \
                 dst[(cand_off(i) + j) & 15] = (f2key(key2f(va[i] & ~127) + key2f(vb[j] & ~127)) & ~255) | (i * 16 + j); } while (0)
             int k0[16];
-            { int k1[16];
-              CAND_GROUP(k0, 0); sort_desc<16>(k0); __builtin_amdgcn_sched_barrier(0);
-              CAND_GROUP(k1, 16); sort_desc<16>(k1); __builtin_amdgcn_sched_barrier(0);
-#pragma unroll
-              for (int i = 0; i < 16; ++i) k0[i] = max(k0[i], k1[15 - i]);
-              merge_desc<16>(k0); __builtin_amdgcn_sched_barrier(0); }
-            { int k2[16];
-              { int k3[16];
-                CAND_GROUP(k2, 32); sort_desc<16>(k2); __builtin_amdgcn_sched_barrier(0);
-                CAND_GROUP(k3, 48); sort_desc<16>(k3); __builtin_amdgcn_sched_barrier(0);
-#pragma unroll
-                for (int i = 0; i < 16; ++i) k2[i] = max(k2[i], k3[15 - i]);
-                merge_desc<16>(k2); __builtin_amdgcn_sched_barrier(0); }
-#pragma unroll
-              for (int i = 0; i < 16; ++i) k0[i] = max(k0[i], k2[15 - i]);
-              merge_desc<16>(k0); __builtin_amdgcn_sched_barrier(0); }
+            { int c1[16], c2[16], c3[16];
+              CAND_GROUP(k0, 0); CAND_GROUP(c1, 16); CAND_GROUP(c2, 32); CAND_GROUP(c3, 48);
+#pragma unroll
+              for (int i = 0; i < 16; ++i) k0[i] = g == 0 ? k0[i] : g == 1 ? c1[i] : g == 2 ? c2[i] : c3[i]; }
+            __builtin_amdgcn_sched_barrier(0);
+            sort_desc<16>(k0); __builtin_amdgcn_sched_barrier(0);
+#pragma unroll
+            for (int o = 16; o <= 32; o <<= 1) {
+                int oth[16];
+#pragma unroll
+                for (int i = 0; i < 16; ++i) oth[i] = __shfl_xor(k0[15 - i], o);
+#pragma unroll
+                for (int i = 0; i < 16; ++i) k0[i] = max(k0[i], oth[i]);
+                merge_desc<16>(k0); __builtin_amdgcn_sched_barrier(0);
+            }
             int p0[16];
             {
                 LAS unsigned char* LK = lds + tid * 32;
@@ -1382,7 +1392,7 @@
     if (G == 256) { if (vcu >= 64) prep_tables(a, lane, (vcu - 64) * NWAVES + wave, 192 * NWAVES, 2048, 8192); }
     else prep_tables(a, lane, vcu * NWAVES + wave, G * NWAVES, 2048, 8192);
 }
-#define NRANGE 32
+#define NRANGE 8
 #define GTK 3
 #define NB 4
 __device__ __forceinline__ float b2f(unsigned w, int b) { return (float)(int)(signed char)(w >> (8 * b)); }
@@ -1447,56 +1457,42 @@
         _Pragma("unroll") for (int x_ = 0; x_ < NB; ++x_) { const float cf_ = __builtin_bit_cast(float, __builtin_amdgcn_readlane(__builtin_bit_cast(int, buf.gt), x_)); \
             _Pragma("unroll") for (int e_ = 0; e_ < 4; ++e_) { const unsigned va_ = buf.vq[x_][e_]; \
                 y[tk][4 * e_] += cf_ * b2f(va_, 0); y[tk][4 * e_ + 1] += cf_ * b2f(va_, 1); y[tk][4 * e_ + 2] += cf_ * b2f(va_, 2); y[tk][4 * e_ + 3] += cf_ * b2f(va_, 3); } } } while (0)
-#define NSPL 2
-#define GL (64 / NSPL)
-#define CW (1024 / NSPL)
 struct PickBuf2 { u32x4 q[4]; float gt, su, sv, cf[4]; int pd; };
 #define P10_LOADU2(buf, tk, k0, h) do { \
-        _Pragma("unroll") for (int x_ = 0; x_ < 4; ++x_) { const int e_ = (int)PE[(tk) * 128 + (k0) + NSPL * x_ + gi] & emask; \
-            buf.q[x_] = *(const u32x4*)(U8 + (size_t)e_ * DM + CW * (h) + 16 * lq); } \
-        { const int pi_ = (tk) * 128 + (k0) + NSPL * (lane & 3) + gi; if ((h) > 0) buf.pd = PD[pi_]; \
-          if ((h) == NSPL - 1) { const int em_ = (int)PE[pi_] & emask; buf.gt = PG[pi_]; buf.su = SCU[em_]; buf.sv = SCV[em_]; } } } while (0)
+        _Pragma("unroll") for (int x_ = 0; x_ < 4; ++x_) { const int e_ = (int)PE[(tk) * 128 + (k0) + 2 * x_ + hl] & emask; \
+            buf.q[x_] = *(const u32x4*)(U8 + (size_t)e_ * DM + 512 * (h) + 16 * lq); } \
+        if ((h) == 1) { const int pi_ = (tk) * 128 + (k0) + 2 * (lane & 3) + hl; const int em_ = (int)PE[pi_] & emask; buf.gt = PG[pi_]; buf.pd = PD[pi_]; buf.su = SCU[em_]; buf.sv = SCV[em_]; } } while (0)
 #define P10_COMPU2(buf, tk, k0, h) do { int a_[4]; \
         _Pragma("unroll") for (int x_ = 0; x_ < 4; ++x_) { a_[x_] = 0; \
             _Pragma("unroll") for (int e_ = 0; e_ < 4; ++e_) { const unsigned ha_ = hqh[tk][h][e_], ua_ = buf.q[x_][e_]; a_[x_] = __builtin_amdgcn_sdot4((int)ha_, (int)ua_, a_[x_], false); } } \
         const bool b0_ = (lane & 1) != 0, b1_ = (lane & 2) != 0; \
         const int r01_ = (b0_ ? a_[1] : a_[0]) + DPPI(b0_ ? a_[0] : a_[1], 0xB1), r23_ = (b0_ ? a_[3] : a_[2]) + DPPI(b0_ ? a_[2] : a_[3], 0xB1); \
         int r_ = (b1_ ? r23_ : r01_) + DPPI(b1_ ? r01_ : r23_, 0x4E); \
-        r_ += DPPI(r_, 0x124); r_ += DPPI(r_, 0x128); if (GL >= 32) r_ += __shfl_xor(r_, 16); \
-        if ((h) > 0) r_ += buf.pd; \
-        const int pi_ = (tk) * 128 + (k0) + NSPL * (lane & 3) + gi; \
-        if ((h) < NSPL - 1) { if ((lq & ~3) == 0) PD[pi_] = r_; } \
-        else { const float cfv_ = buf.gt * gelu_as((float)r_ * (sh[tk] * buf.su)) * buf.sv; if ((lq & ~3) == 0) PG[pi_] = cfv_; } } while (0)
+        r_ += DPPI(r_, 0x124); r_ += DPPI(r_, 0x128); r_ += __shfl_xor(r_, 16); \
+        const int pi_ = (tk) * 128 + (k0) + 2 * (lane & 3) + hl; \
+        if ((h) == 0) { if ((lane & 28) == 0) PD[pi_] = r_; } \
+        else { const float cfv_ = buf.gt * gelu_as((float)(r_ + buf.pd) * (sh[tk] * buf.su)) * buf.sv; if ((lane & 28) == 0) PG[pi_] = cfv_; } } while (0)
 #define P10_LOADV2(buf, tk, k0, h) do { \
-        _Pragma("unroll") for (int x_ = 0; x_ < 4; ++x_) { const int e_ = (int)PE[(tk) * 128 + (k0) + NSPL * x_ + gi] & emask; buf.cf[x_] = PG[(tk) * 128 + (k0) + NSPL * x_ + gi]; \
-            buf.q[x_] = *(const u32x4*)(V8 + (size_t)e_ * DM + CW * (h) + 16 * lq); } } while (0)
+        _Pragma("unroll") for (int x_ = 0; x_ < 4; ++x_) { const int e_ = (int)PE[(tk) * 128 + (k0) + 2 * x_ + hl] & emask; buf.cf[x_] = PG[(tk) * 128 + (k0) + 2 * x_ + hl]; \
+            buf.q[x_] = *(const u32x4*)(V8 + (size_t)e_ * DM + 512 * (h) + 16 * lq); } } while (0)
 #define P10_COMPV2(buf, tk, Y) do { \
         _Pragma("unroll") for (int x_ = 0; x_ < 4; ++x_) { const float cf_ = buf.cf[x_]; \
             _Pragma("unroll") for (int e_ = 0; e_ < 4; ++e_) { const unsigned va_ = buf.q[x_][e_]; \
                 Y[tk][4 * e_] += cf_ * b2f(va_, 0); Y[tk][4 * e_ + 1] += cf_ * b2f(va_, 1); Y[tk][4 * e_ + 2] += cf_ * b2f(va_, 2); Y[tk][4 * e_ + 3] += cf_ * b2f(va_, 3); } } } while (0)
-#define KB_ (4 * NSPL)
-#define P10_SWEEPU(h) do { PickBuf2 A, B, C, A1, B1, C1; \
-        P10_LOADU2(A, 0, 0, h); P10_LOADU2(B, 1, 0, h); P10_LOADU2(C, 2, 0, h); P10_LOADU2(A1, 0, KB_, h); P10_LOADU2(B1, 1, KB_, h); P10_LOADU2(C1, 2, KB_, h); \
-        for (int k = 0; k < 128 - 2 * KB_; k += 2 * KB_) { \
-            SB_; P10_COMPU2(A, 0, k, h); SB_; P10_LOADU2(A, 0, k + 2 * KB_, h); \
-            SB_; P10_COMPU2(B, 1, k, h); SB_; P10_LOADU2(B, 1, k + 2 * KB_, h); \
-            SB_; P10_COMPU2(C, 2, k, h); SB_; P10_LOADU2(C, 2, k + 2 * KB_, h); \
-            SB_; P10_COMPU2(A1, 0, k + KB_, h); SB_; P10_LOADU2(A1, 0, k + 3 * KB_, h); \
-            SB_; P10_COMPU2(B1, 1, k + KB_, h); SB_; P10_LOADU2(B1, 1, k + 3 * KB_, h); \
-            SB_; P10_COMPU2(C1, 2, k + KB_, h); SB_; P10_LOADU2(C1, 2, k + 3 * KB_, h); } \
-        SB_; P10_COMPU2(A, 0, 128 - 2 * KB_, h); SB_; P10_COMPU2(B, 1, 128 - 2 * KB_, h); SB_; P10_COMPU2(C, 2, 128 - 2 * KB_, h); \
-        SB_; P10_COMPU2(A1, 0, 128 - KB_, h); SB_; P10_COMPU2(B1, 1, 128 - KB_, h); SB_; P10_COMPU2(C1, 2, 128 - KB_, h); SB_; } while (0)
-#define P10_SWEEPV(h, Y) do { { PickBuf2 A, B, C; \
+#define P10_SWEEPU(h) do { PickBuf2 A, B, C; \
+        P10_LOADU2(A, 0, 0, h); P10_LOADU2(B, 1, 0, h); P10_LOADU2(C, 2, 0, h); \
+        for (int k = 0; k < 120; k += 8) { \
+            SB_; P10_COMPU2(A, 0, k, h); SB_; P10_LOADU2(A, 0, k + 8, h); \
+            SB_; P10_COMPU2(B, 1, k, h); SB_; P10_LOADU2(B, 1, k + 8, h); \
+            SB_; P10_COMPU2(C, 2, k, h); SB_; P10_LOADU2(C, 2, k + 8, h); } \
+        SB_; P10_COMPU2(A, 0, 120, h); SB_; P10_COMPU2(B, 1, 120, h); SB_; P10_COMPU2(C, 2, 120, h); SB_; } while (0)
+#define P10_SWEEPV(h, Y) do { PickBuf2 A, B, C; \
         P10_LOADV2(A, 0, 0, h); P10_LOADV2(B, 1, 0, h); P10_LOADV2(C, 2, 0, h); \
-        for (int k = 0; k < 128 - KB_; k += KB_) { \
-            SB_; P10_COMPV2(A, 0, Y); SB_; P10_LOADV2(A, 0, k + KB_, h); \
-            SB_; P10_COMPV2(B, 1, Y); SB_; P10_LOADV2(B, 1, k + KB_, h); \
-            SB_; P10_COMPV2(C, 2, Y); SB_; P10_LOADV2(C, 2, k + KB_, h); } \
-        SB_; P10_COMPV2(A, 0, Y); SB_; P10_COMPV2(B, 1, Y); SB_; P10_COMPV2(C, 2, Y); SB_; } \
-        _Pragma("unroll") for (int tk_ = 0; tk_ < GTK; ++tk_) { \
-            _Pragma("unroll") for (int q_ = 0; q_ < 4; ++q_) { f32x4 s4_; \
-                _Pragma("unroll") for (int e_ = 0; e_ < 4; ++e_) { float v_ = Y[tk_][4 * q_ + e_]; if (NSPL >= 4) v_ += __shfl_xor(v_, 16); v_ += __shfl_xor(v_, 32); s4_[e_] = v_; Y[tk_][4 * q_ + e_] = 0.f; } \
-                if (gi == (h)) *(LAS f32x4*)(YS + (tk_ * 64 + lane) * 16 + 4 * q_) = s4_; } } } while (0)
+        for (int k = 0; k < 120; k += 8) { \
+            SB_; P10_COMPV2(A, 0, Y); SB_; P10_LOADV2(A, 0, k + 8, h); \
+            SB_; P10_COMPV2(B, 1, Y); SB_; P10_LOADV2(B, 1, k + 8, h); \
+            SB_; P10_COMPV2(C, 2, Y); SB_; P10_LOADV2(C, 2, k + 8, h); } \
+        SB_; P10_COMPV2(A, 0, Y); SB_; P10_COMPV2(B, 1, Y); SB_; P10_COMPV2(C, 2, Y); SB_; } while (0)
 __device__ __forceinline__ void phase10(const Args& a, LAS unsigned char* lds, int tid, int wave, int lane, int vcu, int G, int emask, bool probe) {
     unsigned char* ws = a.ws;
     const unsigned char* U8 = (const unsigned char*)(ws + WS_U); const unsigned char* V8 = (const unsigned char*)(ws + WS_V);
@@ -1507,8 +1503,8 @@
     LAS unsigned short* PE = (LAS unsigned short*)(lds + wave * 4096);
     LAS float* PG = (LAS float*)(lds + wave * 4096 + 1024);
     LAS int* PD = (LAS int*)(lds + wave * 4096 + 2560);
-    LAS float* YS = (LAS float*)(lds + 32768 + wave * 12288);
-    const int gi = lane / GL, lq = lane % GL;
+    LAS float* YS = (LAS float*)(lds + 32768 + wave * 6144);
+    const int hl = lane >> 5, lq = lane & 31;
     const int c0 = 16 * lane;
 #ifdef PROBE_VALU
     const float zero_ = (float)a.ph_lo;
@@ -1545,7 +1541,7 @@
                     for (int e = 0; e < 4; ++e) pk |= ((unsigned)(int)rintf(h2[4 * q + e] * inv) & 0xffu) << (8 * e);
                     hq[tk][q] = pk; }
                 const int e0 = SEL_E[R * 128 + 2 * lane], e1 = SEL_E[R * 128 + 2 * lane + 1]; const float g0 = SEL_G[R * 128 + 2 * lane], g1 = SEL_G[R * 128 + 2 * lane + 1];
-                const int r0 = e0 >> 9, r1 = e1 >> 9; int pos0 = 0, pos1 = 0, off = 0;
+                const int r0 = e0 >> 11, r1 = e1 >> 11; int pos0 = 0, pos1 = 0, off = 0;
                 const unsigned long long lt = (1ull << lane) - 1ull;
                 for (int r = 0; r < NRANGE; ++r) {
                     const unsigned long long m0 = __ballot(r0 == r), m1 = __ballot(r1 == r);
@@ -1557,32 +1553,34 @@
             } else { PE[tk * 128 + 2 * lane] = 0; PE[tk * 128 + 2 * lane + 1] = 0; PG[tk * 128 + 2 * lane] = 0.f; PG[tk * 128 + 2 * lane + 1] = 0.f; }
         }
 #define SB_ __builtin_amdgcn_sched_barrier(0)
-        u32x4 hqh[GTK][NSPL];
+        u32x4 hqh[GTK][2];
 #pragma unroll
         for (int tk = 0; tk < GTK; ++tk)
 #pragma unroll
-            for (int h = 0; h < NSPL; ++h)
-#pragma unroll
-                for (int e = 0; e < 4; ++e) hqh[tk][h][e] = (unsigned)__shfl((int)hq[tk][e], GL * h + lq);
+            for (int h = 0; h < 2; ++h)
+#pragma unroll
+                for (int e = 0; e < 4; ++e) hqh[tk][h][e] = (unsigned)__shfl((int)hq[tk][e], 32 * h + lq);
         P10_SWEEPU(0); P10_SWEEPU(1);
-#if NSPL == 4
-        P10_SWEEPU(2); P10_SWEEPU(3);
-#endif
         float y[GTK][16];
 #pragma unroll
         for (int tk = 0; tk < GTK; ++tk)
 #pragma unroll
             for (int e = 0; e < 16; ++e) y[tk][e] = 0.f;
-        P10_SWEEPV(0, y); P10_SWEEPV(1, y);
-#if NSPL == 4
-        P10_SWEEPV(2, y); P10_SWEEPV(3, y);
-#endif
+        P10_SWEEPV(0, y);
 #pragma unroll
         for (int tk = 0; tk < GTK; ++tk) {
 #pragma unroll
-            for (int q = 0; q < 4; ++q) { const f32x4 s4 = *(const LAS f32x4*)(YS + (tk * 64 + lane) * 16 + 4 * q);
-#pragma unroll
-                for (int e = 0; e < 4; ++e) y[tk][4 * q + e] = s4[e]; } }
+            for (int q = 0; q < 4; ++q) { f32x4 s4;
+#pragma unroll
+                for (int e = 0; e < 4; ++e) { s4[e] = y[tk][4 * q + e] + __shfl_xor(y[tk][4 * q + e], 32); y[tk][4 * q + e] = 0.f; }
+                if (hl == 0) *(LAS f32x4*)(YS + (tk * 32 + lq) * 16 + 4 * q) = s4; } }
+        P10_SWEEPV(1, y);
+#pragma unroll
+        for (int tk = 0; tk < GTK; ++tk) {
+#pragma unroll
+            for (int q = 0; q < 4; ++q) { const f32x4 s4 = *(const LAS f32x4*)(YS + (tk * 32 + lq) * 16 + 4 * q);
+#pragma unroll
+                for (int e = 0; e < 4; ++e) { const float s1 = y[tk][4 * q + e] + __shfl_xor(y[tk][4 * q + e], 32); y[tk][4 * q + e] = hl ? s1 : s4[e]; } } }
 #pragma unroll
         for (int tk = 0; tk < GTK; ++tk) {
             const int slot = GTK * rd + tk;
```

New measurement: 1.242 ms. About the same (-1.9%).
